# Optimization experiments

Measured on AMD Instinct MI355X. Metric: run time of the kernel, lower is better.

Reference implementation:

```python
"""One inference step (DEPTH=2 layers) of a hybrid decoder trunk, run for a prompt group and a sample group with the same weights.

Layer pattern: even layers = [Mamba-2 SSD heads | sliding-window GQA heads with sinks] as parallel head groups behind one combined input projection and one output projection; odd layers = LongNet-style dilated sliding-window attention (3 (window, dilation) head groups merged by softmax denominators). Every layer: pre-RMSNorm mixer + residual, pre-RMSNorm squared-ReLU MLP + residual. Final RMSNorm.

Inputs:
  x_prompt (BATCH, SEQ, D_MODEL), positions 0..SEQ-1
  x_sample (DEC_BATCH, DEC_SEQ, D_MODEL), positions PAST_LEN..PAST_LEN+DEC_SEQ-1
  state_conv  (N_EVEN, DEC_BATCH, SSD_CONV-1, CONV_DIM)   last pre-conv x/B/C rows
  state_ssm   (N_EVEN, DEC_BATCH, SSD_HEADS, SSD_HEADDIM, SSD_STATE)
  cache_swa_k/v (N_EVEN, DEC_BATCH, min(SWA_WINDOW, PAST_LEN), SWA_KV, HEAD_DIM)  rotated keys / values
  cache_dil_k/v (N_ODD, DEC_BATCH, min(DIL_MAX_WINDOW, PAST_LEN), DIL_KV, HEAD_DIM)
  weights (see setup_inputs)
Output tuple:
  y_prompt (BATCH, SEQ, D_MODEL), y_sample (DEC_BATCH, DEC_SEQ, D_MODEL),
  p_conv (N_EVEN, BATCH, SSD_CONV-1, CONV_DIM), p_ssm (N_EVEN, BATCH, SSD_HEADS, SSD_HEADDIM, SSD_STATE),
  p_swa_k, p_swa_v (N_EVEN, BATCH, min(SWA_WINDOW, SEQ), SWA_KV, HEAD_DIM),
  p_dil_k, p_dil_v (N_ODD, BATCH, min(DIL_MAX_WINDOW, SEQ), DIL_KV, HEAD_DIM),
  s_conv (N_EVEN, DEC_BATCH, SSD_CONV-1, CONV_DIM), s_ssm (N_EVEN, DEC_BATCH, SSD_HEADS, SSD_HEADDIM, SSD_STATE),
  s_swa_k, s_swa_v (N_EVEN, DEC_BATCH, DEC_SEQ, SWA_KV, HEAD_DIM)   new rows,
  s_dil_k, s_dil_v (N_ODD, DEC_BATCH, DEC_SEQ, DIL_KV, HEAD_DIM)    new rows.
"""
import math
import jax, jax.numpy as jnp
from jax import lax
import numpy as np

D_MODEL = 2048
BATCH = 1
SEQ = 8192
DEPTH = 2
DEC_BATCH = 128
DEC_SEQ = 4
PAST_LEN = 8192

N_EVEN = (DEPTH + 1) // 2
N_ODD = DEPTH // 2
HEAD_DIM = 64
ROT_DIM = HEAD_DIM // 4
ROPE_THETA = 500000.0
NORM_EPS = 1e-5
BAND = 128

SSD_HEADDIM = 64
SSD_INNER = D_MODEL
SSD_HEADS = SSD_INNER // SSD_HEADDIM
SSD_GROUPS = 4
SSD_STATE = 128
SSD_CONV = 4
SSD_CHUNK = 128
CONV_DIM = SSD_INNER + 2 * SSD_GROUPS * SSD_STATE

SWA_WINDOW = 128
SWA_HEADS = D_MODEL // HEAD_DIM
SWA_KV = 8
SWA_REP = SWA_HEADS // SWA_KV

DIL_PATTERNS = ((128, 1), (512, 4), (2048, 16))
N_DIL = len(DIL_PATTERNS)
DIL_HEADS = D_MODEL // HEAD_DIM
DIL_KV = 8
DIL_REP = DIL_HEADS // DIL_KV
DIL_MAX_WINDOW = max(w for w, _ in DIL_PATTERNS)

MLP_HIDDEN = 4 * D_MODEL

E_SIZES = (SSD_INNER, CONV_DIM, SSD_HEADS, SWA_HEADS * HEAD_DIM, SWA_KV * HEAD_DIM, SWA_KV * HEAD_DIM)
E_IN = sum(E_SIZES)
E_OUT = SSD_INNER + SWA_HEADS * HEAD_DIM
O_SIZES = (N_DIL * DIL_HEADS * HEAD_DIM, DIL_KV * HEAD_DIM, DIL_KV * HEAD_DIM)
O_IN = sum(O_SIZES)
O_OUT = DIL_HEADS * HEAD_DIM


F32 = jnp.float32


def split_cols(a, sizes):
    idx = np.cumsum(sizes)[:-1].tolist()
    return jnp.split(a, idx, axis=-1)


def rmsnorm(x, g):
    xf = x.astype(F32)
    y = xf * lax.rsqrt(jnp.mean(xf * xf, axis=-1, keepdims=True) + NORM_EPS)
    return (y * g.astype(F32)).astype(x.dtype)


def rope(x, pos):
    half = ROT_DIM // 2
    inv_freq = jnp.exp(jnp.arange(half, dtype=F32) * (-math.log(ROPE_THETA) / half))
    ang = pos.astype(F32)[:, None] * inv_freq[None, :]
    cos = jnp.cos(ang)[None, :, None, :]
    sin = jnp.sin(ang)[None, :, None, :]
    xr = x[..., :ROT_DIM].astype(F32)
    x1, x2 = xr[..., :half], xr[..., half:]
    rot = jnp.concatenate([x1 * cos - x2 * sin, x2 * cos + x1 * sin], axis=-1).astype(x.dtype)
    return jnp.concatenate([rot, x[..., ROT_DIM:]], axis=-1)


def attn_probs(s, mask, sink):
    s = jnp.where(mask, s, -jnp.inf)
    m = jnp.max(s, axis=-1, keepdims=True)
    if sink is not None:
        sk = sink.astype(F32)[:, :, None, None]
        m = jnp.maximum(m, sk)
    e = jnp.exp(s - m)
    denom = jnp.sum(e, axis=-1, keepdims=True)
    if sink is not None:
        denom = denom + jnp.exp(sk - m)
    return e / denom, (m + jnp.log(denom))[..., 0]


def band_attention(q, k, v, max_dist, sink=None):
    b, n, g, r, hd = q.shape
    nb = -(-n // BAND)
    pad = nb * BAND - n
    qb = jnp.pad(q, ((0, 0), (0, pad), (0, 0), (0, 0), (0, 0))).reshape(b, nb, BAND, g, r, hd)
    kp = jnp.pad(k, ((0, 0), (BAND, pad), (0, 0), (0, 0))).reshape(b, nb + 1, BAND, g, hd)
    vp = jnp.pad(v, ((0, 0), (BAND, pad), (0, 0), (0, 0))).reshape(b, nb + 1, BAND, g, hd)
    kb = jnp.concatenate([kp[:, :-1], kp[:, 1:]], axis=2)
    vb = jnp.concatenate([vp[:, :-1], vp[:, 1:]], axis=2)
    qi = jnp.arange(BAND)[:, None]
    kj = jnp.arange(2 * BAND)[None, :] - BAND
    dist = qi - kj
    start = (jnp.arange(nb) * BAND)[:, None, None]
    mask = (dist >= 0) & (dist <= max_dist) & (start + kj >= 0)
    s = jnp.einsum('bcqgrd,bckgd->bcgrqk', qb, kb).astype(F32) * (hd ** -0.5)
    p, lse = attn_probs(s, mask[None, :, None, None], sink)
    o = jnp.einsum('bcgrqk,bckgd->bcqgrd', p.astype(v.dtype), vb).reshape(b, nb * BAND, g, r, hd)[:, :n]
    lse = jnp.transpose(lse, (0, 1, 4, 2, 3)).reshape(b, nb * BAND, g, r)[:, :n]
    return o, lse


def window_attention_cached(q, k_new, v_new, k_prev, v_prev, start_pos, sink):
    T = q.shape[1]
    Lb = k_prev.shape[1]
    kc = jnp.concatenate([k_prev.astype(k_new.dtype), k_new], axis=1)
    vc = jnp.concatenate([v_prev.astype(v_new.dtype), v_new], axis=1)
    qpos = start_pos + jnp.arange(T)
    kpos = start_pos - Lb + jnp.arange(Lb + T)
    dist = qpos[:, None] - kpos[None, :]
    mask = (dist >= 0) & (dist < SWA_WINDOW)
    s = jnp.einsum('btgrd,bkgd->bgrtk', q, kc).astype(F32) * (HEAD_DIM ** -0.5)
    p, _ = attn_probs(s, mask, sink)
    return jnp.einsum('bgrtk,bkgd->btgrd', p.astype(vc.dtype), vc)


def dilated_prompt(q, k, v, dil, max_dist):
    b, L = q.shape[:2]
    n = L // dil
    def to_res(a):
        return jnp.swapaxes(a.reshape((b, n, dil) + a.shape[2:]), 1, 2).reshape((b * dil, n) + a.shape[2:])
    def from_res(a):
        return jnp.swapaxes(a.reshape((b, dil, n) + a.shape[2:]), 1, 2).reshape((b, L) + a.shape[2:])
    o, lse = band_attention(to_res(q), to_res(k), to_res(v), max_dist)
    return from_res(o), from_res(lse)


def dilated_cached(q, k_new, v_new, k_prev, v_prev, window, dil):
    T = q.shape[1]
    Lb = k_prev.shape[1]
    nk = window // dil + 1
    j = Lb + jnp.arange(T)[:, None] - dil * jnp.arange(nk)[None, :]
    valid = j >= 0
    sel = (j < Lb)[None, :, :, None, None]
    jp = jnp.clip(j, 0, Lb - 1)
    jn = jnp.clip(j - Lb, 0, T - 1)
    kg = jnp.where(sel, k_prev[:, jp].astype(k_new.dtype), k_new[:, jn])
    vg = jnp.where(sel, v_prev[:, jp].astype(v_new.dtype), v_new[:, jn])
    s = jnp.einsum('btgrd,btkgd->bgrtk', q, kg).astype(F32) * (HEAD_DIM ** -0.5)
    p, lse = attn_probs(s, valid[None, None, None], None)
    o = jnp.einsum('bgrtk,btkgd->btgrd', p.astype(vg.dtype), vg)
    return o, jnp.transpose(lse, (0, 3, 1, 2))


def ssd_scan(x, dt, a, bm, cm, h0):
    b, L, H, P = x.shape
    G, N = bm.shape[2], bm.shape[3]
    R = H // G
    Q = min(SSD_CHUNK, L)
    nc = -(-L // Q)
    pad = nc * Q - L
    def chunks(t, tail):
        t = jnp.pad(t.astype(F32), ((0, 0), (0, pad)) + ((0, 0),) * (t.ndim - 2))
        return t.reshape((b, nc, Q) + tail)
    xc = chunks(x, (G, R, P))
    dtc = chunks(dt, (G, R))
    bc = chunks(bm, (G, N))
    cc = chunks(cm, (G, N))
    la = dtc * a.reshape(G, R)
    acs = jnp.cumsum(la, axis=2)
    xdt = xc * dtc[..., None]
    acs_t = jnp.moveaxis(acs, 2, -1)
    seg = acs_t[..., :, None] - acs_t[..., None, :]
    causal = jnp.tril(jnp.ones((Q, Q), dtype=bool))
    decay = jnp.exp(jnp.where(causal, seg, -jnp.inf))
    cb = jnp.einsum('bclgn,bcsgn->bcgls', cc, bc)
    y_diag = jnp.einsum('bcgrls,bcsgrp->bclgrp', cb[:, :, :, None] * decay, xdt)
    to_end = jnp.exp(acs[:, :, -1:] - acs)
    states = jnp.einsum('bclgn,bclgr,bclgrp->bcgrpn', bc, to_end, xdt)
    chunk_decay = jnp.exp(acs[:, :, -1])
    def step(h, inp):
        st, dec = inp
        return h * dec[..., None, None] + st, h
    h_last, h_in = lax.scan(step, h0.astype(F32).reshape(b, G, R, P, N),
                            (jnp.moveaxis(states, 1, 0), jnp.moveaxis(chunk_decay, 1, 0)))
    h_in = jnp.moveaxis(h_in, 0, 1)
    y_off = jnp.einsum('bclgn,bcgrpn,bclgr->bclgrp', cc, h_in, jnp.exp(acs))
    y = (y_diag + y_off).reshape(b, nc * Q, H, P)[:, :L]
    return y, h_last.reshape(b, H, P, N)


def ssd_branch(z, xbc, dt_raw, conv_prev, ssm_prev, conv_w, conv_b, dt_bias, a_log, d_skip, gate_norm):
    b, L, _ = xbc.shape
    xp = jnp.concatenate([conv_prev.astype(xbc.dtype), xbc], axis=1)
    acc = conv_b
    for i in range(SSD_CONV):
        acc = acc + xp[:, i:i + L] * conv_w[i]
    xbc_c = jax.nn.silu(acc)
    new_conv = xp[:, L:]
    xs, bm, cm = split_cols(xbc_c, (SSD_INNER, SSD_GROUPS * SSD_STATE, SSD_GROUPS * SSD_STATE))
    dt = jax.nn.softplus(dt_raw.astype(F32) + dt_bias.astype(F32))
    a = -jnp.exp(a_log.astype(F32))
    xh = xs.reshape(b, L, SSD_HEADS, SSD_HEADDIM)
    y, h_last = ssd_scan(xh, dt, a, bm.reshape(b, L, SSD_GROUPS, SSD_STATE),
                         cm.reshape(b, L, SSD_GROUPS, SSD_STATE), ssm_prev)
    y = y + d_skip.astype(F32)[:, None] * xh.astype(F32)
    y = y.reshape(b, L, SSD_INNER) * jax.nn.silu(z.astype(F32))
    yg = y.reshape(b, L, SSD_GROUPS, SSD_INNER // SSD_GROUPS)
    yg = yg * lax.rsqrt(jnp.mean(yg * yg, axis=-1, keepdims=True) + NORM_EPS)
    y = yg.reshape(b, L, SSD_INNER) * gate_norm.astype(F32)
    return y.astype(z.dtype), new_conv, h_last


def even_mixer(x, start_pos, conv_prev, ssm_prev, k_prev, v_prev, w_in, conv_w, conv_b,
               dt_bias, a_log, d_skip, gate_norm, sinks, w_out):
    b, L, _ = x.shape
    z, xbc, dt_raw, q, k, v = split_cols(x @ w_in, E_SIZES)
    ssd_out, new_conv, new_ssm = ssd_branch(z, xbc, dt_raw, conv_prev, ssm_prev, conv_w, conv_b,
                                            dt_bias, a_log, d_skip, gate_norm)
    pos = start_pos + jnp.arange(L)
    q = rope(q.reshape(b, L, SWA_HEADS, HEAD_DIM), pos).reshape(b, L, SWA_KV, SWA_REP, HEAD_DIM)
    k = rope(k.reshape(b, L, SWA_KV, HEAD_DIM), pos)
    v = v.reshape(b, L, SWA_KV, HEAD_DIM)
    sink = sinks.reshape(SWA_KV, SWA_REP)
    if k_prev is None:
        att, _ = band_attention(q, k, v, SWA_WINDOW - 1, sink)
        keep = min(SWA_WINDOW, L)
        k_out, v_out = k[:, L - keep:], v[:, L - keep:]
    else:
        att = window_attention_cached(q, k, v, k_prev, v_prev, start_pos, sink)
        k_out, v_out = k, v
    mixed = jnp.concatenate([ssd_out, att.reshape(b, L, SWA_HEADS * HEAD_DIM).astype(ssd_out.dtype)], axis=-1)
    return mixed @ w_out, new_conv, new_ssm, k_out, v_out


def odd_mixer(x, start_pos, k_prev, v_prev, w_in, w_out):
    b, L, _ = x.shape
    q, k, v = split_cols(x @ w_in, O_SIZES)
    pos = start_pos + jnp.arange(L)
    q = rope(q.reshape(b, L, N_DIL * DIL_HEADS, HEAD_DIM), pos).reshape(b, L, N_DIL, DIL_KV, DIL_REP, HEAD_DIM)
    k = rope(k.reshape(b, L, DIL_KV, HEAD_DIM), pos)
    v = v.reshape(b, L, DIL_KV, HEAD_DIM)
    outs, lses = [], []
    for gi, (window, dil) in enumerate(DIL_PATTERNS):
        if k_prev is None:
            o, lse = dilated_prompt(q[:, :, gi], k, v, dil, window // dil)
        else:
            o, lse = dilated_cached(q[:, :, gi], k, v, k_prev, v_prev, window, dil)
        outs.append(o)
        lses.append(lse)
    wts = jax.nn.softmax(jnp.stack(lses), axis=0)
    merged = jnp.einsum('nbtgr,nbtgrd->btgrd', wts, jnp.stack(outs).astype(F32))
    y = merged.reshape(b, L, DIL_HEADS * HEAD_DIM).astype(x.dtype) @ w_out
    if k_prev is None:
        keep = min(DIL_MAX_WINDOW, L)
        k_out, v_out = k[:, L - keep:], v[:, L - keep:]
    else:
        k_out, v_out = k, v
    return y, k_out, v_out


def sq_relu_mlp(x, w1, w2):
    return jnp.square(jax.nn.relu(x @ w1)) @ w2


def run_trunk(x, start_pos, conv_prev, ssm_prev, swa_k_prev, swa_v_prev, dil_k_prev, dil_v_prev,
              norm_mix, norm_mlp, e_w_in, e_conv_w, e_conv_b, e_dt_bias, e_a_log, e_d_skip,
              e_gate_norm, e_sinks, e_w_out, o_w_in, o_w_out, mlp_w1, mlp_w2, norm_final):
    b = x.shape[0]
    cached = conv_prev is not None
    convs, ssms, swa_ks, swa_vs, dil_ks, dil_vs = [], [], [], [], [], []
    h = x
    for layer in range(DEPTH):
        hn = rmsnorm(h, norm_mix[layer])
        if layer % 2 == 0:
            e = layer // 2
            if cached:
                cp, sp, kp, vp = conv_prev[e], ssm_prev[e], swa_k_prev[e], swa_v_prev[e]
            else:
                cp = jnp.zeros((b, SSD_CONV - 1, CONV_DIM), x.dtype)
                sp = jnp.zeros((b, SSD_HEADS, SSD_HEADDIM, SSD_STATE), F32)
                kp, vp = None, None
            y, c_new, s_new, k_new, v_new = even_mixer(
                hn, start_pos, cp, sp, kp, vp, e_w_in[e], e_conv_w[e], e_conv_b[e], e_dt_bias[e],
                e_a_log[e], e_d_skip[e], e_gate_norm[e], e_sinks[e], e_w_out[e])
            convs.append(c_new)
            ssms.append(s_new)
            swa_ks.append(k_new)
            swa_vs.append(v_new)
        else:
            o = layer // 2
            kp = dil_k_prev[o] if cached else None
            vp = dil_v_prev[o] if cached else None
            y, k_new, v_new = odd_mixer(hn, start_pos, kp, vp, o_w_in[o], o_w_out[o])
            dil_ks.append(k_new)
            dil_vs.append(v_new)
        h = h + y
        h = h + sq_relu_mlp(rmsnorm(h, norm_mlp[layer]), mlp_w1[layer], mlp_w2[layer])
    return (rmsnorm(h, norm_final), jnp.stack(convs), jnp.stack(ssms), jnp.stack(swa_ks),
            jnp.stack(swa_vs), jnp.stack(dil_ks), jnp.stack(dil_vs))


def setup_inputs(seed: int = 0) -> dict:
    key = jax.random.key(seed)
    ks = jax.random.split(key, 24)
    def nrm(k, shape, scale):
        return jax.random.normal(k, shape, F32) * scale
    buf_swa = min(SWA_WINDOW, PAST_LEN)
    buf_dil = min(DIL_MAX_WINDOW, PAST_LEN)
    dt0 = jnp.exp(jax.random.uniform(ks[13], (N_EVEN, SSD_HEADS), F32, math.log(1e-3), math.log(1e-1)))
    dt_bias = dt0 + jnp.log(-jnp.expm1(-dt0))
    a_log = jnp.log(jax.random.uniform(ks[14], (N_EVEN, SSD_HEADS), F32, 1.0, 16.0))
    return {
        'x_prompt': nrm(ks[0], (BATCH, SEQ, D_MODEL), 1.0),
        'x_sample': nrm(ks[1], (DEC_BATCH, DEC_SEQ, D_MODEL), 1.0),
        'state_conv': nrm(ks[2], (N_EVEN, DEC_BATCH, SSD_CONV - 1, CONV_DIM), 1.0),
        'state_ssm': nrm(ks[3], (N_EVEN, DEC_BATCH, SSD_HEADS, SSD_HEADDIM, SSD_STATE), 0.1),
        'cache_swa_k': nrm(ks[4], (N_EVEN, DEC_BATCH, buf_swa, SWA_KV, HEAD_DIM), 1.0),
        'cache_swa_v': nrm(ks[5], (N_EVEN, DEC_BATCH, buf_swa, SWA_KV, HEAD_DIM), 1.0),
        'cache_dil_k': nrm(ks[6], (N_ODD, DEC_BATCH, buf_dil, DIL_KV, HEAD_DIM), 1.0),
        'cache_dil_v': nrm(ks[7], (N_ODD, DEC_BATCH, buf_dil, DIL_KV, HEAD_DIM), 1.0),
        'norm_mix': 1.0 + nrm(ks[8], (DEPTH, D_MODEL), 0.02),
        'norm_mlp': 1.0 + nrm(ks[9], (DEPTH, D_MODEL), 0.02),
        'e_w_in': nrm(ks[10], (N_EVEN, D_MODEL, E_IN), D_MODEL ** -0.5),
        'e_conv_w': nrm(ks[11], (N_EVEN, SSD_CONV, CONV_DIM), SSD_CONV ** -0.5),
        'e_conv_b': nrm(ks[12], (N_EVEN, CONV_DIM), 0.02),
        'e_dt_bias': dt_bias,
        'e_a_log': a_log,
        'e_d_skip': 1.0 + nrm(ks[15], (N_EVEN, SSD_HEADS), 0.02),
        'e_gate_norm': 1.0 + nrm(ks[16], (N_EVEN, SSD_INNER), 0.02),
        'e_sinks': nrm(ks[17], (N_EVEN, SWA_HEADS), 0.5),
        'e_w_out': nrm(ks[18], (N_EVEN, E_OUT, D_MODEL), E_OUT ** -0.5),
        'o_w_in': nrm(ks[19], (N_ODD, D_MODEL, O_IN), D_MODEL ** -0.5),
        'o_w_out': nrm(ks[20], (N_ODD, O_OUT, D_MODEL), O_OUT ** -0.5),
        'mlp_w1': nrm(ks[21], (DEPTH, D_MODEL, MLP_HIDDEN), D_MODEL ** -0.5),
        'mlp_w2': nrm(ks[22], (DEPTH, MLP_HIDDEN, D_MODEL), MLP_HIDDEN ** -0.5),
        'norm_final': 1.0 + nrm(ks[23], (D_MODEL,), 0.02),
    }


def reference(x_prompt, x_sample, state_conv, state_ssm, cache_swa_k, cache_swa_v, cache_dil_k, cache_dil_v,
              norm_mix, norm_mlp, e_w_in, e_conv_w, e_conv_b, e_dt_bias, e_a_log, e_d_skip, e_gate_norm,
              e_sinks, e_w_out, o_w_in, o_w_out, mlp_w1, mlp_w2, norm_final):
    weights = (norm_mix, norm_mlp, e_w_in, e_conv_w, e_conv_b, e_dt_bias, e_a_log, e_d_skip, e_gate_norm,
               e_sinks, e_w_out, o_w_in, o_w_out, mlp_w1, mlp_w2, norm_final)
    y_prompt, p_conv, p_ssm, p_swa_k, p_swa_v, p_dil_k, p_dil_v = run_trunk(
        x_prompt, 0, None, None, None, None, None, None, *weights)
    y_sample, s_conv, s_ssm, s_swa_k, s_swa_v, s_dil_k, s_dil_v = run_trunk(
        x_sample, PAST_LEN, state_conv, state_ssm, cache_swa_k, cache_swa_v, cache_dil_k, cache_dil_v, *weights)
    return (y_prompt, y_sample, p_conv, p_ssm, p_swa_k, p_swa_v, p_dil_k, p_dil_v,
            s_conv, s_ssm, s_swa_k, s_swa_v, s_dil_k, s_dil_v)
```

## Files before the change

### kernel.hip

```cpp
#include <hip/hip_runtime.h>
#include <cstdio>
#include <cstdint>

#define GAS __attribute__((address_space(1)))
#define LAS __attribute__((address_space(3)))
typedef unsigned short bf16;
typedef unsigned v4u __attribute__((ext_vector_type(4)));
typedef unsigned v2u __attribute__((ext_vector_type(2)));
typedef float f32x2 __attribute__((ext_vector_type(2)));
typedef float f32x4 __attribute__((ext_vector_type(4)));
typedef float f32x16 __attribute__((ext_vector_type(16)));
typedef short bf16x8 __attribute__((ext_vector_type(8)));
typedef short s16x4 __attribute__((ext_vector_type(4)));
typedef __bf16 bf16x2_t __attribute__((ext_vector_type(2)));
typedef GAS unsigned gu32;
#define RLX_AGENT __ATOMIC_RELAXED, __HIP_MEMORY_SCOPE_AGENT
#define DI __device__ __forceinline__

DI unsigned pk2(float lo, float hi) { f32x2 v = {lo, hi}; bf16x2_t b = __builtin_convertvector(v, bf16x2_t); return __builtin_bit_cast(unsigned, b); }
DI float bflo(unsigned u) { return __uint_as_float(u << 16); }
DI float bfhi(unsigned u) { return __uint_as_float(u & 0xffff0000u); }
DI float wave_sum(float v) {
#pragma unroll
    for (int o = 1; o < 64; o <<= 1) v += __shfl_xor(v, o);
    return v;
}
DI int crow(int reg, int h) { return (reg & 3) + 8 * (reg >> 2) + 4 * h; }
#define MFMA32(a, b, c) __builtin_amdgcn_mfma_f32_32x32x16_bf16((a), (b), (c), 0, 0, 0)
DI s16x4 trr(const LAS unsigned char* p) { return __builtin_bit_cast(s16x4, __builtin_amdgcn_ds_read_tr16_b64_v4i16((LAS s16x4*)p)); }
DI bf16x8 cat8(s16x4 lo, s16x4 hi) { return __builtin_shufflevector(lo, hi, 0, 1, 2, 3, 4, 5, 6, 7); }
DI bf16x8 pack8(float a0, float a1, float a2, float a3, float a4, float a5, float a6, float a7) {
    v4u p; p.x = pk2(a0, a1); p.y = pk2(a2, a3); p.z = pk2(a4, a5); p.w = pk2(a6, a7); return __builtin_bit_cast(bf16x8, p);
}
DI float fexp2(float x) { return __builtin_amdgcn_exp2f(x); }
DI float fexp(float x) { return __builtin_amdgcn_exp2f(x * 1.4426950408889634f); }
DI float sigmoidf_(float x) { return 1.0f / (1.0f + fexp(-x)); }
DI float siluf_(float x) { return x * sigmoidf_(x); }
DI float softplusf_(float x) { return x > 20.f ? x : log1pf(__expf(x)); }

namespace pg8 {
#define PG8_LAS __attribute__((address_space(3)))
typedef unsigned short bf16_t;
typedef short bf16x8 __attribute__((ext_vector_type(8)));
typedef float f32x4 __attribute__((ext_vector_type(4)));
typedef unsigned u32x4 __attribute__((ext_vector_type(4)));
constexpr int BM = 256, BK = 64, HALF = 128, HTB = HALF * BK * 2  , STAGE_BYTES = 8 * HTB, NXCD = 8, WGM = 8;

__host__ __device__ __forceinline__ int lds_byte(int r, int c) { const int st = (r >> 4) * 2 + (c >> 5), rr = r & 15, cc = c & 31, ob = rr * 64 + cc * 2; return st * 1024 + (ob ^ (((ob >> 9) & 1) << 5)); }
__host__ __device__ __forceinline__ void stage_rc(int b, int& R, int& C) { const int st = b / 1024, sb = b % 1024, swz = sb ^ (((sb >> 9) & 1) << 5); R = (st >> 1) * 16 + swz / 64; C = (st & 1) * 32 + (swz % 64) / 2; }
__host__ __device__ __forceinline__ int perm32(int rho) { const int n = rho >> 4, i = rho & 15; return 8 * (i >> 2) + 4 * n + (i & 3); }

struct Unit { int pm, pn, k0, nt; };
struct Gemm { const bf16_t* A; const bf16_t* Bt; int M, N, K; };

struct StaticOrder {
    int nM, nN, nwg, G, c, ntf;
    __host__ __device__ void init(int M, int N, int G_, int c_, int K_) { nM = M / BM; nN = N / BM; nwg = nM * nN; G = G_; c = c_; ntf = K_ / BK; }
    __host__ __device__ bool next(int i, Unit& u) const {
        const long L = (long)i * G + c; if (L >= nwg) return false;
        int wgid = (int)L; { const int q = nwg / NXCD, r = nwg % NXCD, xcd = wgid % NXCD, off = wgid / NXCD; wgid = (xcd < r ? xcd * (q + 1) : r * (q + 1) + (xcd - r) * q) + off; }
        const int nig = WGM * nN, gid = wgid / nig, fm = gid * WGM, gsz = (nM - fm) < WGM ? (nM - fm) : WGM;
        u.pm = fm + ((wgid % nig) % gsz); u.pn = (wgid % nig) / gsz; u.k0 = 0; u.nt = ntf; return true;
    }
    __device__ __forceinline__ void a_ready(const Unit&) const {}
    __device__ __forceinline__ void done(const Unit&) const {}
};

template <class Epi, class Sched, bool ALIGN_EPI = false, bool SP2 = false>
__device__ __forceinline__ void gemm_phase(PG8_LAS unsigned char* lds, const Gemm g, const Sched& S, const Epi& E) {
    const int tid = threadIdx.x, wid = __builtin_amdgcn_readfirstlane(tid >> 6), lane = tid & 63, wr = wid >> 2, wc = wid & 3, fr = lane & 15, fq = lane >> 4;
    const int K = g.K;
    unsigned voffA[2], voffB[2];
#pragma unroll
    for (int i = 0; i < 2; ++i) { int R, C; stage_rc(tid * 16 + i * 8192, R, C); const int Rb = Epi::PERM ? ((R & ~31) + perm32(R & 31)) : R;
        voffA[i] = (unsigned)(R * K + C) * 2u; voffB[i] = (unsigned)(Rb * K + C) * 2u; }
    const size_t kstep = (size_t)(BK * 2);
    const size_t hstep = (size_t)HALF * K * 2;
    const size_t tstep = 2 * hstep;
    const unsigned ldsw = (unsigned)wid * 1024u;
    const int aoff = lds_byte(wr * 64 + fr, fq * 8), boff = lds_byte(wc * 32 + fr, fq * 8);
#define PG8_SA(b, h) (((b) * 2 + (h)) * HTB)
#define PG8_SB(b, h) ((4 + (b) * 2 + (h)) * HTB)
#define PG8_STAGE(bufoff, gbase, voff) do { _Pragma("unroll") for (int _i = 0; _i < 2; ++_i) \
        __builtin_amdgcn_global_load_lds((const unsigned*)((const char*)(gbase) + (voff)[_i]), (PG8_LAS unsigned*)(lds + (bufoff) + ldsw + _i * 8192), 16, 0, 0); } while (0)
#define PG8_LDA(dst, b, h) do { _Pragma("unroll") for (int m = 0; m < 4; ++m) _Pragma("unroll") for (int k = 0; k < 2; ++k) dst[m][k] = *(const PG8_LAS bf16x8*)(lds + PG8_SA(b, h) + aoff + m * 2048 + k * 1024); } while (0)
#define PG8_LDB(dst, b, h) do { _Pragma("unroll") for (int n = 0; n < 2; ++n) _Pragma("unroll") for (int k = 0; k < 2; ++k) dst[n][k] = *(const PG8_LAS bf16x8*)(lds + PG8_SB(b, h) + boff + n * 2048 + k * 1024); } while (0)
#define PG8_MMA(ai, bj, At, Bt) do { __builtin_amdgcn_s_setprio(1); _Pragma("unroll") for (int m = 0; m < 4; ++m) _Pragma("unroll") for (int n = 0; n < 2; ++n) _Pragma("unroll") for (int k = 0; k < 2; ++k) \
        acc[ai][bj][m][n] = __builtin_amdgcn_mfma_f32_16x16x32_bf16(Bt[n][k], At[m][k], acc[ai][bj][m][n], 0, 0, 0); __builtin_amdgcn_s_setprio(0); } while (0)
#define PG8_WAIT_V(n) asm volatile("s_waitcnt vmcnt(" #n ")" ::: "memory")
#define PG8_WAIT_L(n) asm volatile("s_waitcnt lgkmcnt(" #n ")" ::: "memory")
#define PG8_BAR __builtin_amdgcn_s_barrier()
#define PG8_SCHED __builtin_amdgcn_sched_barrier(0)
    Unit cur, nxt; int ui = 0;
    if (!S.next(0, cur)) return;
    f32x4 acc[2][2][4][2];
#pragma unroll
    for (int a = 0; a < 2; ++a)
#pragma unroll
        for (int b = 0; b < 2; ++b)
#pragma unroll
            for (int m = 0; m < 4; ++m)
#pragma unroll
                for (int n = 0; n < 2; ++n) acc[a][b][m][n] = (f32x4){0.f, 0.f, 0.f, 0.f};
    bf16x8 At[4][2], B0[2][2], B1[2][2];
    const char* cA = (const char*)g.A + (size_t)cur.pm * tstep + (size_t)cur.k0 * 2; const char* cB = (const char*)g.Bt + (size_t)cur.pn * tstep + (size_t)cur.k0 * 2;
    S.a_ready(cur);
    if constexpr (SP2) {
        PG8_STAGE(PG8_SB(0, 0), cB, voffB); PG8_STAGE(PG8_SB(0, 1), cB + hstep, voffB); PG8_STAGE(PG8_SA(0, 0), cA, voffA); PG8_STAGE(PG8_SA(0, 1), cA + hstep, voffA);
        if (wr == 1) PG8_BAR;
        PG8_WAIT_V(2); PG8_BAR;
        PG8_STAGE(PG8_SB(1, 0), cB + kstep, voffB); PG8_STAGE(PG8_SA(1, 0), cA + kstep, voffA); PG8_STAGE(PG8_SB(1, 1), cB + hstep + kstep, voffB);
        PG8_WAIT_V(6); PG8_BAR;
    } else {
        PG8_STAGE(PG8_SB(0, 0), cB, voffB); PG8_STAGE(PG8_SA(0, 0), cA, voffA); PG8_STAGE(PG8_SB(0, 1), cB + hstep, voffB); PG8_STAGE(PG8_SA(0, 1), cA + hstep, voffA);
        if (wr == 1) PG8_BAR;
        PG8_WAIT_V(4); PG8_BAR;
        PG8_STAGE(PG8_SB(1, 0), cB + kstep, voffB); PG8_STAGE(PG8_SA(1, 0), cA + kstep, voffA); PG8_STAGE(PG8_SB(1, 1), cB + hstep + kstep, voffB);
        PG8_WAIT_V(6); PG8_BAR;
    }
    for (;;) {
        const bool has_next = S.next(ui + 1, nxt);
        const char* nA = has_next ? (const char*)g.A + (size_t)nxt.pm * tstep + (size_t)nxt.k0 * 2 : cA; const char* nB = has_next ? (const char*)g.Bt + (size_t)nxt.pn * tstep + (size_t)nxt.k0 * 2 : cB;
        const int nt = cur.nt;
        for (int t = 0; t < nt; t += 2) {
            const bool last = (t == nt - 2);
            const char* a1 = cA + (size_t)(t + 1) * kstep;
            const char* a2 = last ? nA : cA + (size_t)(t + 2) * kstep; const char* b2 = last ? nB : cB + (size_t)(t + 2) * kstep;
            const char* a3 = a2 + kstep; const char* b3 = b2 + kstep;
            if (last && has_next) S.a_ready(nxt);
            if constexpr (SP2) {
            PG8_LDB(B0, 0, 0); PG8_LDB(B1, 0, 1); PG8_SCHED; PG8_LDA(At, 0, 0); PG8_STAGE(PG8_SA(1, 1), a1 + hstep, voffA);
            PG8_WAIT_V(8); PG8_WAIT_L(0); PG8_BAR; PG8_MMA(0, 0, At, B0); PG8_MMA(0, 1, At, B1); PG8_BAR; PG8_SCHED;
            PG8_LDA(At, 0, 1); PG8_STAGE(PG8_SB(0, 0), b2, voffB); PG8_STAGE(PG8_SB(0, 1), b2 + hstep, voffB); PG8_STAGE(PG8_SA(0, 0), a2, voffA);
            PG8_WAIT_V(8); PG8_WAIT_L(0); PG8_BAR; PG8_MMA(1, 0, At, B0); PG8_MMA(1, 1, At, B1); PG8_BAR; PG8_SCHED;
            PG8_LDB(B0, 1, 0); PG8_LDB(B1, 1, 1); PG8_SCHED; PG8_LDA(At, 1, 0); PG8_STAGE(PG8_SA(0, 1), a2 + hstep, voffA);
            PG8_WAIT_V(8); PG8_WAIT_L(0); PG8_BAR; PG8_MMA(0, 0, At, B0); PG8_MMA(0, 1, At, B1); PG8_BAR; PG8_SCHED;
            PG8_LDA(At, 1, 1); PG8_STAGE(PG8_SB(1, 0), b3, voffB); PG8_STAGE(PG8_SB(1, 1), b3 + hstep, voffB); PG8_STAGE(PG8_SA(1, 0), a3, voffA);
            PG8_WAIT_V(8); PG8_WAIT_L(0); PG8_BAR; PG8_MMA(1, 0, At, B0); PG8_MMA(1, 1, At, B1); PG8_BAR; PG8_SCHED;
            } else {
            PG8_LDB(B0, 0, 0); PG8_SCHED; PG8_LDA(At, 0, 0); PG8_STAGE(PG8_SA(1, 1), a1 + hstep, voffA);
            PG8_WAIT_L(8); PG8_BAR; PG8_WAIT_L(0); PG8_MMA(0, 0, At, B0); PG8_BAR; PG8_SCHED;
            PG8_LDB(B1, 0, 1); PG8_STAGE(PG8_SB(0, 0), b2, voffB);
            PG8_BAR; PG8_WAIT_L(0); PG8_MMA(0, 1, At, B1); PG8_BAR;
            PG8_LDA(At, 0, 1); PG8_STAGE(PG8_SA(0, 0), a2, voffA);
            PG8_BAR; PG8_WAIT_L(0); PG8_MMA(1, 0, At, B0); PG8_BAR; PG8_SCHED;
            PG8_STAGE(PG8_SB(0, 1), b2 + hstep, voffB);
            PG8_WAIT_V(6); PG8_BAR; PG8_MMA(1, 1, At, B1); PG8_BAR;
            PG8_LDB(B0, 1, 0); PG8_SCHED; PG8_LDA(At, 1, 0); PG8_STAGE(PG8_SA(0, 1), a2 + hstep, voffA);
            PG8_WAIT_L(8); PG8_BAR; PG8_WAIT_L(0); PG8_MMA(0, 0, At, B0); PG8_BAR; PG8_SCHED;
            PG8_LDB(B1, 1, 1); PG8_STAGE(PG8_SB(1, 0), b3, voffB);
            PG8_BAR; PG8_WAIT_L(0); PG8_MMA(0, 1, At, B1); PG8_BAR;
            PG8_LDA(At, 1, 1); PG8_STAGE(PG8_SA(1, 0), a3, voffA);
            PG8_BAR; PG8_WAIT_L(0); PG8_MMA(1, 0, At, B0); PG8_BAR; PG8_SCHED;
            PG8_STAGE(PG8_SB(1, 1), b3 + hstep, voffB);
            PG8_WAIT_V(6); PG8_BAR; PG8_MMA(1, 1, At, B1); PG8_BAR;
            }
        }
        if constexpr (ALIGN_EPI) { if (wr == 0) PG8_BAR; }
        if constexpr (!Epi::AFTER_DRAIN) { E(acc, cur, wr, wc, fr, fq); S.done(cur); }
        if (!has_next) break;
#pragma unroll
        for (int a = 0; a < 2; ++a)
#pragma unroll
            for (int b = 0; b < 2; ++b)
#pragma unroll
                for (int m = 0; m < 4; ++m)
#pragma unroll
                    for (int n = 0; n < 2; ++n) acc[a][b][m][n] = (f32x4){0.f, 0.f, 0.f, 0.f};
        cur = nxt; cA = nA; cB = nB; ++ui;
        if constexpr (ALIGN_EPI) { if (wr == 1) PG8_BAR; }
    }
    PG8_WAIT_V(0);
    if constexpr (!ALIGN_EPI) { if (wr == 0) PG8_BAR; }
    PG8_BAR;
    if constexpr (Epi::AFTER_DRAIN) { E.fused(acc, cur, wr, wc, fr, fq, lds, wid, lane); S.done(cur); }
#undef PG8_SA
#undef PG8_SB
#undef PG8_STAGE
#undef PG8_LDA
#undef PG8_LDB
#undef PG8_MMA
#undef PG8_WAIT_V
#undef PG8_WAIT_L
#undef PG8_BAR
#undef PG8_SCHED
}
}

constexpr int NWAVES = 8, NTHR = 512;
constexpr int DM = 2048, MP = 8192, MS = 512, MROWS = MP + MS;
constexpr int N1 = 8448, N5 = 7168, FF = 8192, KMIX = 4096;
constexpr int C_Z = 0, C_XBC = 2048, C_Q = 5120, C_K = 7168, C_V = 7680, C_DT = 8192;
constexpr int O_Q = 0, O_K = 6144, O_V = 6656;
constexpr int CONVD = 3072;
constexpr float EPS = 1e-5f;
constexpr int NPH = 18;
#ifndef MK_ONE_LAUNCH
#define MK_ONE_LAUNCH 1
#endif

constexpr size_t OUT_YP = 0, OUT_YS = OUT_YP + (size_t)MP * DM, OUT_PCONV = OUT_YS + (size_t)MS * DM, OUT_PSSM = OUT_PCONV + 3 * CONVD,
    OUT_PSWAK = OUT_PSSM + 32 * 64 * 128, OUT_PSWAV = OUT_PSWAK + 128 * 512, OUT_PDILK = OUT_PSWAV + 128 * 512, OUT_PDILV = OUT_PDILK + 2048 * 512,
    OUT_SCONV = OUT_PDILV + 2048 * 512, OUT_SSSM = OUT_SCONV + 128 * 3 * CONVD, OUT_SSWAK = OUT_SSSM + (size_t)128 * 32 * 64 * 128,
    OUT_SSWAV = OUT_SSWAK + 512 * 512, OUT_SDILK = OUT_SSWAV + 512 * 512, OUT_SDILV = OUT_SDILK + 512 * 512, OUT_END = OUT_SDILV + 512 * 512;

constexpr size_t MiB = 1u << 20;
constexpr size_t WS_CTL = 0, CTL_ZERO_BYTES = 1 * MiB;
constexpr size_t WS_ROPE = 1 * MiB, WS_DT = 2 * MiB, WS_CD = 4 * MiB, WS_LSE = 5 * MiB;
constexpr size_t WS_W1T = 16 * MiB, WS_W2T = 50 * MiB, WS_WM1T = 66 * MiB, WS_WM2T = 130 * MiB, WS_W5T = 194 * MiB, WS_W6T = 222 * MiB;
constexpr size_t WS_XN = 230 * MiB, WS_P1 = 264 * MiB, WS_XC = 405 * MiB, WS_ST = 453 * MiB, WS_HIN = 517 * MiB, WS_MIX = 549 * MiB, WS_H = 617 * MiB;
constexpr size_t WS_U = 685 * MiB, WS_P5 = 821 * MiB, WS_O3 = 940 * MiB, WS_MRG = 1042 * MiB, WS_PART = 1076 * MiB, WS_END = 1140 * MiB;
static_assert(WS_W1T + (size_t)N1 * DM * 2 <= WS_W2T && WS_P1 + (size_t)MROWS * N1 * 2 <= WS_XC && WS_U + (size_t)MROWS * FF * 2 <= WS_P5 && WS_P5 + (size_t)MROWS * N5 * 2 <= WS_O3 && WS_O3 + (size_t)3 * MROWS * DM * 2 <= WS_MRG, "ws map");
constexpr int CW_TMO = 0, CW_BAR = 4096;

constexpr int LDS_BYTES = 163840 - 1024;
constexpr int MISC_OFF = LDS_BYTES - 256;

#define XB_TMO      128
#define XB_XCNT(j)  (256  + 64 * (j))
#define XB_XSUB(j)  (1280 + 64 * (j))
#define XB_XGEN(j)  (2304 + 64 * (j))
#define XB_TOP      3328
#define XB_TOPGEN   3392
#define XCD_BAR_WORDS 3456
#define XB_SPIN_CAP (1u << 18)

__device__ __forceinline__ unsigned xb_ld(unsigned* p)              { return __hip_atomic_load(p, __ATOMIC_RELAXED, __HIP_MEMORY_SCOPE_AGENT); }
__device__ __forceinline__ unsigned xb_add(unsigned* p, unsigned v) { return __hip_atomic_fetch_add(p, v, __ATOMIC_RELAXED, __HIP_MEMORY_SCOPE_AGENT); }
__device__ __forceinline__ unsigned xb_xcc_id() { return (unsigned)__builtin_amdgcn_s_getreg((3 << 11) | 20) & 0xFu; }
#define XB_SPIN(cond, bar) do { unsigned _sp = 0; while (cond) { __builtin_amdgcn_s_sleep(1); \
    if ((++_sp & 255u) == 0u) { if (xb_ld(&(bar)[XB_TMO])) break; if (_sp > XB_SPIN_CAP) { atomicAdd(&(bar)[XB_TMO], 1u); break; } } } } while (0)

struct XcdBarrier {
    unsigned* bar; unsigned x;
    volatile LAS unsigned* st;
};

__device__ __forceinline__ XcdBarrier xcd_barrier_post(unsigned* bar, volatile LAS unsigned* st) {
    XcdBarrier b; b.bar = bar; b.x = xb_xcc_id(); b.st = st;
    if (threadIdx.x == 0) (void)xb_add(&bar[XB_XCNT(b.x)], 1u);
    return b;
}
__device__ __forceinline__ void xcd_barrier_complete(unsigned* bar, unsigned x, unsigned& nloc, unsigned& nx) {
    const unsigned G = gridDim.x * gridDim.y * gridDim.z;
    unsigned sum, cnt, mine, sp = 0u;
    for (;;) {
        sum = 0u; cnt = 0u; mine = 0u;
#pragma unroll
        for (unsigned j = 0; j < 16; ++j) { const unsigned c = xb_ld(&bar[XB_XCNT(j)]); sum += c; cnt += (c > 0u) ? 1u : 0u; mine = (j == x) ? c : mine; }
        if (sum == G) break;
        __builtin_amdgcn_s_sleep(1);
        if ((++sp & 255u) == 0u) { if (xb_ld(&bar[XB_TMO])) break; if (sp > XB_SPIN_CAP) { atomicAdd(&bar[XB_TMO], 1u); break; } }
    }
    nloc = mine > 0u ? mine : 1u; nx = cnt > 0u ? cnt : 1u;
}

__device__ __forceinline__ void xcd_barrier(const XcdBarrier& b) {
    asm volatile("s_waitcnt vmcnt(0)" ::: "memory");
    __syncthreads();
    if (threadIdx.x == 0) {
        unsigned* bar = b.bar;
        __builtin_amdgcn_s_waitcnt(0);
        unsigned nloc = b.st[0], nx = b.st[1];
        if (nloc == 0u) { xcd_barrier_complete(bar, b.x, nloc, nx); b.st[0] = nloc; b.st[1] = nx; }
        const unsigned old = xb_add(&bar[XB_XSUB(b.x)], 1u);
        const unsigned gen = old / nloc;
        if (old + 1u == (gen + 1u) * nloc) {
            __builtin_amdgcn_fence(__ATOMIC_RELEASE, "agent");
            asm volatile("s_waitcnt vmcnt(0)" ::: "memory");
            const unsigned og = xb_add(&bar[XB_TOP], 1u);
            const unsigned tg = og / nx;
            if (og + 1u == (tg + 1u) * nx) xb_add(&bar[XB_TOPGEN], 1u);
            else XB_SPIN(xb_ld(&bar[XB_TOPGEN]) == tg, bar);
            __builtin_amdgcn_fence(__ATOMIC_ACQUIRE, "agent");
            xb_add(&bar[XB_XGEN(b.x)], 1u);
            asm volatile("s_waitcnt vmcnt(0)" ::: "memory");
        } else {
            XB_SPIN(xb_ld(&bar[XB_XGEN(b.x)]) == gen, bar);
            __builtin_amdgcn_fence(__ATOMIC_ACQUIRE, "agent");
            asm volatile("s_waitcnt vmcnt(0)" ::: "memory");
        }
    }
    __syncthreads();
}

namespace pg8 {
DI void st_bf16x8(bf16* p, f32x4 v0, f32x4 v1) { v4u w; w.x = pk2(v0[0], v0[1]); w.y = pk2(v0[2], v0[3]); w.z = pk2(v1[0], v1[1]); w.w = pk2(v1[2], v1[3]); *(v4u*)p = w; }
DI void st_f32x8(float* p, f32x4 v0, f32x4 v1) { *(f32x4*)p = v0; *(f32x4*)(p + 4) = v1; }
DI int row_pos(int r) { return r < MP ? r : MP + (r & 3); }
DI void rope8(f32x4& v0, f32x4& v1, const float* rope, int pos, int fq) {
    f32x4 o0, o1;
#pragma unroll
    for (int e = 0; e < 4; ++e) { o0[e] = __shfl_xor(v0[e], 16); o1[e] = __shfl_xor(v1[e], 16); }
    if (fq < 2) {
        const f32x4 c0 = *(const f32x4*)(rope + pos * 16), c1 = *(const f32x4*)(rope + pos * 16 + 4), s0 = *(const f32x4*)(rope + pos * 16 + 8), s1 = *(const f32x4*)(rope + pos * 16 + 12);
        const float sg = fq == 0 ? -1.f : 1.f;
        v0 = v0 * c0 + (o0 * s0) * sg; v1 = v1 * c1 + (o1 * s1) * sg;
    }
}
struct EpiProj1 {
    static constexpr bool PERM = true, AFTER_DRAIN = false;
    bf16* P1; float* DT; const float* rope; float* out;
    DI void operator()(const f32x4 (&acc)[2][2][4][2], const Unit& u, int wr, int wc, int fr, int fq) const {
        const int pn = u.pn, row0 = u.pm * BM + wr * 64 + fr;
        if (pn == 32) {
            if (wc == 0) {
#pragma unroll
                for (int ai = 0; ai < 2; ++ai)
#pragma unroll
                    for (int m = 0; m < 4; ++m) { const int r = row0 + ai * HALF + m * 16; st_f32x8(DT + (size_t)r * 32 + 8 * fq, acc[ai][0][m][0], acc[ai][0][m][1]); }
            }
            return;
        }
        const bool dorope = (pn >= 20 && pn < 30) && ((wc & 1) == 0);
#pragma unroll
        for (int ai = 0; ai < 2; ++ai)
#pragma unroll
            for (int m = 0; m < 4; ++m) {
                const int r = row0 + ai * HALF + m * 16, pos = row_pos(r);
#pragma unroll
                for (int bj = 0; bj < 2; ++bj) {
                    const int cb = pn * BM + bj * HALF + wc * 32 + 8 * fq;
                    f32x4 v0 = acc[ai][bj][m][0], v1 = acc[ai][bj][m][1];
                    if (dorope) rope8(v0, v1, rope, pos, fq);
                    st_bf16x8(P1 + (size_t)r * N1 + cb, v0, v1);
                    if (u.pm >= 31) {
                        if (pn >= 8 && pn < 20) {
                            const int c = cb - C_XBC;
                            if (r >= MP - 3 && r < MP) st_f32x8(out + OUT_PCONV + (size_t)(r - (MP - 3)) * CONVD + c, v0, v1);
                            if (r >= MP) { const int t = (r - MP) & 3, b = (r - MP) >> 2; if (t >= 1) st_f32x8(out + OUT_SCONV + ((size_t)b * 3 + (t - 1)) * CONVD + c, v0, v1); }
                        } else if (pn >= 28 && pn < 30) {
                            const int c = cb - C_K;
                            if (r >= MP - 128 && r < MP) st_f32x8(out + OUT_PSWAK + (size_t)(r - (MP - 128)) * 512 + c, v0, v1);
                            if (r >= MP) st_f32x8(out + OUT_SSWAK + (size_t)(r - MP) * 512 + c, v0, v1);
                        } else if (pn >= 30) {
                            const int c = cb - C_V;
                            if (r >= MP - 128 && r < MP) st_f32x8(out + OUT_PSWAV + (size_t)(r - (MP - 128)) * 512 + c, v0, v1);
                            if (r >= MP) st_f32x8(out + OUT_SSWAV + (size_t)(r - MP) * 512 + c, v0, v1);
                        }
                    }
                }
            }
    }
};
struct EpiProj5 {
    static constexpr bool PERM = true, AFTER_DRAIN = false;
    bf16* P5; const float* rope; float* out;
    DI void operator()(const f32x4 (&acc)[2][2][4][2], const Unit& u, int wr, int wc, int fr, int fq) const {
        const int pn = u.pn, row0 = u.pm * BM + wr * 64 + fr;
        const bool dorope = (pn < 26) && ((wc & 1) == 0);
#pragma unroll
        for (int ai = 0; ai < 2; ++ai)
#pragma unroll
            for (int m = 0; m < 4; ++m) {
                const int r = row0 + ai * HALF + m * 16, pos = row_pos(r);
#pragma unroll
                for (int bj = 0; bj < 2; ++bj) {
                    const int cb = pn * BM + bj * HALF + wc * 32 + 8 * fq;
                    f32x4 v0 = acc[ai][bj][m][0], v1 = acc[ai][bj][m][1];
                    if (dorope) rope8(v0, v1, rope, pos, fq);
                    st_bf16x8(P5 + (size_t)r * N5 + cb, v0, v1);
                    if (u.pm >= 24 && pn >= 24) {
                        const bool isk = pn < 26; const int c = cb - (isk ? O_K : O_V);
                        if (r >= MP - 2048 && r < MP) st_f32x8(out + (isk ? OUT_PDILK : OUT_PDILV) + (size_t)(r - (MP - 2048)) * 512 + c, v0, v1);
                        if (r >= MP) st_f32x8(out + (isk ? OUT_SDILK : OUT_SDILV) + (size_t)(r - MP) * 512 + c, v0, v1);
                    }
                }
            }
    }
};
struct SplitOrder {
    StaticOrder P; int K;
    DI void init(int G_, int c_, int K_) { P.init(MP, DM, G_, c_, K_); K = K_; }
    DI bool next(int i, Unit& u) const {
        const int L = i * P.G + P.c; if (L >= 512) return false;
        if (L < 256) { const int q = L / P.G; StaticOrder T = P; T.c = L - q * P.G; return T.next(q, u); }
        const int s = L - 256, unit = s >> 4, sl = s & 15; u.pm = 32 + (unit >> 3); u.pn = unit & 7; u.k0 = sl * (K / 16); u.nt = K / 16 / BK; return true;
    }
    DI void a_ready(const Unit&) const {}
    DI void done(const Unit&) const {}
};
struct EpiRes {
    static constexpr bool PERM = true, AFTER_DRAIN = false;
    const float* resP; float* H; float* PART;
    DI void operator()(const f32x4 (&acc)[2][2][4][2], const Unit& u, int wr, int wc, int fr, int fq) const {
        const int row0 = u.pm * BM + wr * 64 + fr;
        if (u.pm >= 32) {
            float* pb = PART + (size_t)(u.k0 / (u.nt * BK)) * MS * DM;
#pragma unroll
            for (int ai = 0; ai < 2; ++ai)
#pragma unroll
                for (int m = 0; m < 4; ++m) {
                    const int r = row0 + ai * HALF + m * 16 - MP;
#pragma unroll
                    for (int bj = 0; bj < 2; ++bj) st_f32x8(pb + (size_t)r * DM + u.pn * BM + bj * HALF + wc * 32 + 8 * fq, acc[ai][bj][m][0], acc[ai][bj][m][1]);
                }
            return;
        }
#pragma unroll
        for (int ai = 0; ai < 2; ++ai)
#pragma unroll
            for (int m = 0; m < 4; ++m) {
                const int r = row0 + ai * HALF + m * 16;
                const float* rp = resP + (size_t)r * DM;
#pragma unroll
                for (int bj = 0; bj < 2; ++bj) {
                    const int cb = u.pn * BM + bj * HALF + wc * 32 + 8 * fq;
                    const f32x4 a0 = *(const f32x4*)(rp + cb), a1 = *(const f32x4*)(rp + cb + 4);
                    st_f32x8(H + (size_t)r * DM + cb, acc[ai][bj][m][0] + a0, acc[ai][bj][m][1] + a1);
                }
            }
    }
};
struct EpiSq {
    static constexpr bool PERM = true, AFTER_DRAIN = false;
    bf16* U;
    DI void operator()(const f32x4 (&acc)[2][2][4][2], const Unit& u, int wr, int wc, int fr, int fq) const {
        const int row0 = u.pm * BM + wr * 64 + fr;
#pragma unroll
        for (int ai = 0; ai < 2; ++ai)
#pragma unroll
            for (int m = 0; m < 4; ++m) {
                const int r = row0 + ai * HALF + m * 16;
#pragma unroll
                for (int bj = 0; bj < 2; ++bj) {
                    const int cb = u.pn * BM + bj * HALF + wc * 32 + 8 * fq;
                    f32x4 v0 = acc[ai][bj][m][0], v1 = acc[ai][bj][m][1];
#pragma unroll
                    for (int e = 0; e < 4; ++e) { const float a = fmaxf(v0[e], 0.f), b = fmaxf(v1[e], 0.f); v0[e] = a * a; v1[e] = b * b; }
                    st_bf16x8(U + (size_t)r * FF + cb, v0, v1);
                }
            }
    }
};
}

struct Frame {
    LAS unsigned char* lds;
    int tid, lane, wave, G, bid;
    const float* const* in; float* out; unsigned char* ws;
};
#define LDS_WAIT() asm volatile("s_waitcnt lgkmcnt(0)" ::: "memory")

DI void transpose_item(const float* W, int N, bf16* WT, int K, int k0, int n0, int drow0, LAS float* scr, int lane) {
#pragma unroll 8
    for (int i = 0; i < 32; ++i) { const int kk = 2 * i + (lane >> 5); scr[kk * 33 + (lane & 31)] = W[(size_t)(k0 + kk) * N + n0 + (lane & 31)]; }
    LDS_WAIT(); asm volatile("" ::: "memory");
    const int c = lane & 7;
#pragma unroll
    for (int j = 0; j < 4; ++j) { const int n = (lane >> 3) + 8 * j; const LAS float* s = scr + (8 * c) * 33 + n;
        v4u o; o.x = pk2(s[0 * 33], s[1 * 33]); o.y = pk2(s[2 * 33], s[3 * 33]); o.z = pk2(s[4 * 33], s[5 * 33]); o.w = pk2(s[6 * 33], s[7 * 33]);
        *(GAS v4u*)(WT + (size_t)(drow0 + n) * K + k0 + 8 * c) = o; }
    LDS_WAIT(); asm volatile("" ::: "memory");
}
DI int remap_w1(int n) { return n < 5120 ? n : (n < 5152 ? n - 5120 + C_DT : n - 32); }
DI void rms_row_bf16(const float* xrow, const float* g, bf16* orow, int lane) {
    const GAS f32x4* xr = (const GAS f32x4*)xrow + lane;
    f32x4 v[8]; float s = 0.f;
#pragma unroll
    for (int j = 0; j < 8; ++j) { v[j] = xr[64 * j]; s += (v[j].x * v[j].x + v[j].y * v[j].y) + (v[j].z * v[j].z + v[j].w * v[j].w); }
    const float rs = 1.0f / sqrtf(wave_sum(s) * (1.f / DM) + EPS);
    const GAS f32x4* gr = (const GAS f32x4*)g + lane;
    GAS v2u* o8 = (GAS v2u*)orow + lane;
#pragma unroll
    for (int j = 0; j < 8; ++j) { const f32x4 gg = gr[64 * j]; v2u o; o.x = pk2(v[j].x * rs * gg.x, v[j].y * rs * gg.y); o.y = pk2(v[j].z * rs * gg.z, v[j].w * rs * gg.w); o8[64 * j] = o; }
}
DI void rms_row_f32(const float* xrow, const float* g, float* orow, int lane) {
    const GAS f32x4* xr = (const GAS f32x4*)xrow + lane;
    f32x4 v[8]; float s = 0.f;
#pragma unroll
    for (int j = 0; j < 8; ++j) { v[j] = xr[64 * j]; s += (v[j].x * v[j].x + v[j].y * v[j].y) + (v[j].z * v[j].z + v[j].w * v[j].w); }
    const float rs = 1.0f / sqrtf(wave_sum(s) * (1.f / DM) + EPS);
    const GAS f32x4* gr = (const GAS f32x4*)g + lane;
    GAS f32x4* o = (GAS f32x4*)orow + lane;
#pragma unroll
    for (int j = 0; j < 8; ++j) { const f32x4 gg = gr[64 * j]; o[64 * j] = v[j] * rs * gg; }
}
template <bool F32OUT>
DI void norm_sample_rows(Frame& F, float* HS, const float* g, bf16* XNS, float* OUTS) {
    LAS float* red = (LAS float*)F.lds;
    const float* PART = (const float*)(F.ws + WS_PART);
    for (int rp = F.bid; rp < MS / 2; rp += F.G) {
        const int row = 2 * rp + (F.wave >> 2), col = (F.wave & 3) * 512 + 4 * F.lane;
        float* hrow = HS + (size_t)row * DM; const float* prow = PART + (size_t)row * DM;
        f32x4 v0 = *(const GAS f32x4*)(hrow + col), v1 = *(const GAS f32x4*)(hrow + col + 256);
#pragma unroll
        for (int s = 0; s < 16; ++s) { v0 += *(const GAS f32x4*)(prow + (size_t)s * MS * DM + col); v1 += *(const GAS f32x4*)(prow + (size_t)s * MS * DM + col + 256); }
        *(GAS f32x4*)(hrow + col) = v0; *(GAS f32x4*)(hrow + col + 256) = v1;
        float ss = (v0.x * v0.x + v0.y * v0.y) + (v0.z * v0.z + v0.w * v0.w) + (v1.x * v1.x + v1.y * v1.y) + (v1.z * v1.z + v1.w * v1.w);
        ss = wave_sum(ss);
        __syncthreads();
        if (F.lane == 0) red[F.wave] = ss;
        __syncthreads();
        const int w0 = F.wave & 4; const float tot = (red[w0] + red[w0 + 1]) + (red[w0 + 2] + red[w0 + 3]);
        const float rs = 1.0f / sqrtf(tot * (1.f / DM) + EPS);
        const f32x4 g0 = *(const f32x4*)(g + col), g1 = *(const f32x4*)(g + col + 256);
        if (F32OUT) { *(GAS f32x4*)(OUTS + (size_t)row * DM + col) = v0 * rs * g0; *(GAS f32x4*)(OUTS + (size_t)row * DM + col + 256) = v1 * rs * g1; }
        else { v2u a, b; a.x = pk2(v0.x * rs * g0.x, v0.y * rs * g0.y); a.y = pk2(v0.z * rs * g0.z, v0.w * rs * g0.w); b.x = pk2(v1.x * rs * g1.x, v1.y * rs * g1.y); b.y = pk2(v1.z * rs * g1.z, v1.w * rs * g1.w);
            *(GAS v2u*)(XNS + (size_t)row * DM + col) = a; *(GAS v2u*)(XNS + (size_t)row * DM + col + 256) = b; }
    }
}
DI void norm_phase(Frame& F, const float* HP, float* HS, const float* g, bf16* XN, bool partials) {
    const int gw = F.bid * NWAVES + F.wave, NGW = F.G * NWAVES;
    if (partials) norm_sample_rows<false>(F, HS, g, XN + (size_t)MP * DM, nullptr);
    const int mend = partials ? MP : MROWS;
    for (int m = gw; m < mend; m += NGW) rms_row_bf16(m < MP ? HP + (size_t)m * DM : HS + (size_t)(m - MP) * DM, g, XN + (size_t)m * DM, F.lane);
}

DI void p0_prologue(Frame& F) {
    LAS float* scr = (LAS float*)(F.lds + F.wave * 16384);
    const int gw = F.bid * NWAVES + F.wave, NGW = F.G * NWAVES, lane = F.lane;
    unsigned char* ws = F.ws;
    constexpr int I0 = 32 * 257, I1 = 64 * 64, I2 = 32 * 256, I4 = 128 * 64, I6 = 32 * 224, I7 = 32 * 64;
    constexpr int NITEMS = I0 + I1 + 2 * I2 + 2 * I4 + I6 + I7;
    for (int it = gw; it < NITEMS; it += NGW) {
        int r = it;
        if (r < I0) { const int kb = r / 257, nb = r % 257; transpose_item(F.in[10], 8224, (bf16*)(ws + WS_W1T), 2048, 64 * kb, 32 * nb, remap_w1(32 * nb), scr, lane); continue; } r -= I0;
        if (r < I1) { const int kb = r / 64, nb = r % 64; transpose_item(F.in[18], 2048, (bf16*)(ws + WS_W2T), 4096, 64 * kb, 32 * nb, 32 * nb, scr, lane); continue; } r -= I1;
        if (r < 2 * I2) { const int l = r / I2, q = r % I2, kb = q / 256, nb = q % 256; transpose_item(F.in[21] + (size_t)l * 2048 * 8192, 8192, (bf16*)(ws + WS_WM1T) + (size_t)l * 8192 * 2048, 2048, 64 * kb, 32 * nb, 32 * nb, scr, lane); continue; } r -= 2 * I2;
        if (r < 2 * I4) { const int l = r / I4, q = r % I4, kb = q / 64, nb = q % 64; transpose_item(F.in[22] + (size_t)l * 8192 * 2048, 2048, (bf16*)(ws + WS_WM2T) + (size_t)l * 2048 * 8192, 8192, 64 * kb, 32 * nb, 32 * nb, scr, lane); continue; } r -= 2 * I4;
        if (r < I6) { const int kb = r / 224, nb = r % 224; transpose_item(F.in[19], 7168, (bf16*)(ws + WS_W5T), 2048, 64 * kb, 32 * nb, 32 * nb, scr, lane); continue; } r -= I6;
        { const int kb = r / 64, nb = r % 64; transpose_item(F.in[20], 2048, (bf16*)(ws + WS_W6T), 2048, 64 * kb, 32 * nb, 32 * nb, scr, lane); }
    }
    { GAS v4u* z = (GAS v4u*)((bf16*)(ws + WS_W1T) + (size_t)8224 * 2048); const int n16 = 224 * 2048 * 2 / 16;
      for (int i = F.bid * NTHR + F.tid; i < n16; i += F.G * NTHR) z[i] = (v4u){0u, 0u, 0u, 0u}; }
    { float* rope = (float*)(ws + WS_ROPE);
      for (int i = F.bid * NTHR + F.tid; i < 8196 * 8; i += F.G * NTHR) {
          const int pos = i >> 3, k = i & 7;
          const double invf = k == 0 ? 1.0 : k == 1 ? 0.193922758102417 : k == 2 ? 0.03760603442788124 : k == 3 ? 0.007292666472494602 : k == 4 ? 0.0014142136787995696 : k == 5 ? 0.00027424818836152554 : k == 6 ? 5.318298644851893e-05 : 1.031338433676865e-05;
          const float angf = (float)pos * (float)invf;
          const double rev = (double)angf * 0.15915494309189535;
          const float fr = (float)(rev - __builtin_rint(rev));
          rope[pos * 16 + k] = __builtin_amdgcn_cosf(fr); rope[pos * 16 + 8 + k] = __builtin_amdgcn_sinf(fr);
      } }
    { const GAS f32x4* src = (const GAS f32x4*)F.in[1]; GAS f32x4* dst = (GAS f32x4*)((float*)(ws + WS_H) + (size_t)MP * DM);
      for (int i = F.bid * NTHR + F.tid; i < MS * DM / 4; i += F.G * NTHR) dst[i] = src[i]; }
    norm_phase(F, F.in[0], (float*)F.in[1], F.in[8], (bf16*)(ws + WS_XN), false);
}

constexpr int AT_KSTR = 144;
constexpr int AT_K = 0, AT_V = 256 * AT_KSTR;
template <bool SINK>
DI void attn_prompt_unit(Frame& F, const bf16* QKV, int ld, int qcol0, int kcol, int vcol, int dil, int rho, int cb, int maxd,
                         const float* sink4, bf16* O, int ldo, int ocol0, float* lse, int hq0) {
    LAS unsigned char* lds = F.lds;
    const int tid = F.tid, lane = F.lane, wave = F.wave, r = lane & 31, h = lane >> 5;
    __syncthreads();
#pragma unroll
    for (int i = 0; i < 4; ++i) {
        const int c = tid + NTHR * i, row = c >> 3, ch = c & 7;
        const int mk = 128 * (cb - 1) + row;
        v4u kv = (v4u){0u, 0u, 0u, 0u}, vv = (v4u){0u, 0u, 0u, 0u};
        if (mk >= 0) { const size_t t = (size_t)mk * dil + rho; kv = *(const GAS v4u*)(QKV + t * ld + kcol + 8 * ch); vv = *(const GAS v4u*)(QKV + t * ld + vcol + 8 * ch); }
        *(LAS v4u*)(lds + AT_K + row * AT_KSTR + ch * 16) = kv;
        *(LAS v4u*)(lds + AT_V + (ch >> 2) * 16384 + row * 64 + (ch & 3) * 16) = vv;
    }
    __syncthreads();
    const int g4 = (lane >> 4) & 1, q4 = (lane & 15) >> 2, p4 = lane & 3;
#pragma unroll 1
    for (int jb = wave; jb < 16; jb += 8) {
        const int qt = jb & 3, rep = jb >> 2;
        const int mq = 128 * cb + 32 * qt + r; const size_t tq = (size_t)mq * dil + rho;
        bf16x8 qf[4];
        { const bf16* qp = QKV + tq * ld + qcol0 + rep * 64 + 8 * h;
#pragma unroll
          for (int ks = 0; ks < 4; ++ks) qf[ks] = *(const GAS bf16x8*)(qp + 16 * ks); }
        f32x16 X[5];
#pragma unroll
        for (int kt = 0; kt < 5; ++kt) {
#pragma unroll
            for (int e = 0; e < 16; ++e) X[kt][e] = 0.f;
#pragma unroll
            for (int ks = 0; ks < 4; ++ks) {
                const bf16x8 kf = *(const LAS bf16x8*)(lds + AT_K + (32 * qt + 32 * kt + r) * AT_KSTR + (16 * ks + 8 * h) * 2);
                X[kt] = MFMA32(kf, qf[ks], X[kt]);
            }
            __builtin_amdgcn_sched_barrier(0);
        }
        const float NEG = -3.0e38f;
        float mx = NEG;
#pragma unroll
        for (int kt = 0; kt < 5; ++kt)
#pragma unroll
            for (int e = 0; e < 16; ++e) {
                const int jw = 32 * kt + crow(e, h), dist = 128 + r - jw;
                const bool ok = (dist >= 0) && (dist <= maxd) && (cb > 0 || (32 * qt + jw) >= 128);
                X[kt][e] = ok ? X[kt][e] : NEG;
                mx = fmaxf(mx, X[kt][e]);
            }
        mx = fmaxf(mx, __shfl_xor(mx, 32));
        float msc = mx * 0.125f; float sk = 0.f;
        if (SINK) { sk = sink4[rep]; msc = fmaxf(msc, sk); }
        const float c1 = 0.125f * 1.4426950408889634f, c2 = msc * 1.4426950408889634f;
        float den = 0.f;
#pragma unroll
        for (int kt = 0; kt < 5; ++kt)
#pragma unroll
            for (int e = 0; e < 16; ++e) { const float p = fexp2(X[kt][e] * c1 - c2); X[kt][e] = p; den += p; }
        den += __shfl_xor(den, 32);
        if (SINK) den += fexp2((sk - msc) * 1.4426950408889634f);
        f32x16 Oa[2];
#pragma unroll
        for (int d = 0; d < 2; ++d)
#pragma unroll
            for (int e = 0; e < 16; ++e) Oa[d][e] = 0.f;
#pragma unroll
        for (int kt = 0; kt < 5; ++kt)
#pragma unroll
            for (int s = 0; s < 2; ++s) {
                const bf16x8 pf = pack8(X[kt][8 * s], X[kt][8 * s + 1], X[kt][8 * s + 2], X[kt][8 * s + 3], X[kt][8 * s + 4], X[kt][8 * s + 5], X[kt][8 * s + 6], X[kt][8 * s + 7]);
                const int krow0 = 32 * qt + 32 * kt + 16 * s + 4 * h + q4;
#pragma unroll
                for (int d = 0; d < 2; ++d) {
                    const LAS unsigned char* vp = lds + AT_V + d * 16384 + krow0 * 64 + 32 * g4 + 8 * p4;
                    const bf16x8 vf = cat8(trr(vp), trr(vp + 8 * 64));
                    Oa[d] = MFMA32(vf, pf, Oa[d]);
                }
                __builtin_amdgcn_sched_barrier(0);
            }
        const float inv = 1.0f / den;
        bf16* op = O + tq * ldo + ocol0 + rep * 64;
#pragma unroll
        for (int d = 0; d < 2; ++d)
#pragma unroll
            for (int rq = 0; rq < 4; ++rq) {
                v2u w; w.x = pk2(Oa[d][4 * rq] * inv, Oa[d][4 * rq + 1] * inv); w.y = pk2(Oa[d][4 * rq + 2] * inv, Oa[d][4 * rq + 3] * inv);
                *(GAS v2u*)(op + 32 * d + 8 * rq + 4 * h) = w;
            }
        if (lse != nullptr && h == 0) lse[tq * 32 + hq0 + rep] = msc + __logf(den);
    }
}

DI void attn_sample_swa_unit(Frame& F, int b, int g) {
    LAS float* Ks = (LAS float*)F.lds;
    LAS float* Vs = Ks + 132 * 65;
    LAS float* Qs = Vs + 132 * 64;
    LAS float* Ps = Qs + 16 * 64;
    const int tid = F.tid;
    const bf16* P1 = (const bf16*)(F.ws + WS_P1);
    const float* ck = F.in[4] + (size_t)b * 128 * 512 + g * 64; const float* cv = F.in[5] + (size_t)b * 128 * 512 + g * 64;
    __syncthreads();
    for (int i = tid; i < 132 * 64; i += NTHR) {
        const int j = i >> 6, d = i & 63; float kk, vv;
        if (j < 128) { kk = ck[(size_t)j * 512 + d]; vv = cv[(size_t)j * 512 + d]; }
        else { const size_t row = (size_t)(MP + 4 * b + (j - 128)) * N1; kk = bflo(P1[row + C_K + g * 64 + d]); vv = bflo(P1[row + C_V + g * 64 + d]); }
        Ks[j * 65 + d] = kk; Vs[j * 64 + d] = vv;
    }
    for (int i = tid; i < 16 * 64; i += NTHR) { const int qr = i >> 6, d = i & 63, rep = qr >> 2, t = qr & 3;
        Qs[i] = bflo(P1[(size_t)(MP + 4 * b + t) * N1 + C_Q + (4 * g + rep) * 64 + d]); }
    __syncthreads();
    const int qr = tid >> 5, ln = tid & 31, rep = qr >> 2, t = qr & 3;
    float sc[5]; float mx = -3.0e38f;
#pragma unroll
    for (int i = 0; i < 5; ++i) {
        const int j = ln + 32 * i; float s = -3.0e38f;
        if (j < 132) {
            const bool ok = j < 128 ? (j > t) : ((j - 128) <= t);
            if (ok) { float a = 0.f;
#pragma unroll 16
                for (int d = 0; d < 64; ++d) a += Qs[qr * 64 + d] * Ks[j * 65 + d];
                s = a * 0.125f; }
        }
        sc[i] = s; mx = fmaxf(mx, s);
    }
#pragma unroll
    for (int o = 1; o < 32; o <<= 1) mx = fmaxf(mx, __shfl_xor(mx, o));
    const float sk = F.in[17][4 * g + rep]; mx = fmaxf(mx, sk);
    float den = 0.f;
#pragma unroll
    for (int i = 0; i < 5; ++i) { const float p = sc[i] > -1.0e38f ? fexp(sc[i] - mx) : 0.f; sc[i] = p; den += p; }
#pragma unroll
    for (int o = 1; o < 32; o <<= 1) den += __shfl_xor(den, o);
    den += fexp(sk - mx);
    const float inv = 1.0f / den;
#pragma unroll
    for (int i = 0; i < 5; ++i) { const int j = ln + 32 * i; if (j < 132) Ps[qr * 136 + j] = sc[i] * inv; }
    __syncthreads();
    float o0 = 0.f, o1 = 0.f;
    for (int j = 0; j < 132; ++j) { const float p = Ps[qr * 136 + j]; o0 += p * Vs[j * 64 + 2 * ln]; o1 += p * Vs[j * 64 + 2 * ln + 1]; }
    bf16* MIX = (bf16*)(F.ws + WS_MIX);
    *(GAS unsigned*)(MIX + (size_t)(MP + 4 * b + t) * KMIX + 2048 + (4 * g + rep) * 64 + 2 * ln) = pk2(o0, o1);
}

constexpr int SD_ROWS = 516, SD_KSTR = 144, SD_K = 0, SD_V = SD_ROWS * SD_KSTR, SD_VH = SD_ROWS * 64, SD_OB = SD_V + 2 * SD_VH, SD_LB = SD_OB + 3 * 16 * 64 * 4;
DI void attn_sample_dil_unit(Frame& F, int b, int g) {
    LAS unsigned char* lds = F.lds;
    LAS float* Ob = (LAS float*)(lds + SD_OB);
    LAS float* Lb = (LAS float*)(lds + SD_LB);
    const int tid = F.tid, wave = F.wave, lane = F.lane, r = lane & 31, h = lane >> 5;
    const bf16* P5 = (const bf16*)(F.ws + WS_P5);
    const float* ck = F.in[6] + (size_t)b * 2048 * 512 + g * 64; const float* cv = F.in[7] + (size_t)b * 2048 * 512 + g * 64;
    const int g4 = (lane >> 4) & 1, q4 = (lane & 15) >> 2, p4 = lane & 3;
#pragma unroll 1
    for (int pass = 0; pass < 2; ++pass) {
        __syncthreads();
#pragma unroll
        for (int it = 0; it < 9; ++it) {
            const int item = tid + NTHR * it;
            if (item < SD_ROWS * 8) {
                const int row = item >> 3, ch = item & 7;
                int off;
                if (pass == 0) off = row - 512; else { const int t = row / 129, k = row - 129 * t; off = t - 16 * k; }
                v4u kq, vq;
                if (off < 0) {
                    const float* kp = ck + (size_t)(2048 + off) * 512 + 8 * ch; const float* vp = cv + (size_t)(2048 + off) * 512 + 8 * ch;
                    const f32x4 k0 = *(const GAS f32x4*)kp, k1 = *(const GAS f32x4*)(kp + 4), v0 = *(const GAS f32x4*)vp, v1 = *(const GAS f32x4*)(vp + 4);
                    kq.x = pk2(k0[0], k0[1]); kq.y = pk2(k0[2], k0[3]); kq.z = pk2(k1[0], k1[1]); kq.w = pk2(k1[2], k1[3]);
                    vq.x = pk2(v0[0], v0[1]); vq.y = pk2(v0[2], v0[3]); vq.z = pk2(v1[0], v1[1]); vq.w = pk2(v1[2], v1[3]);
                } else {
                    const bf16* rp = P5 + (size_t)(MP + 4 * b + off) * N5 + g * 64 + 8 * ch;
                    kq = *(const GAS v4u*)(rp + O_K); vq = *(const GAS v4u*)(rp + O_V);
                }
                *(LAS v4u*)(lds + SD_K + row * SD_KSTR + ch * 16) = kq;
                *(LAS v4u*)(lds + SD_V + (ch >> 2) * SD_VH + row * 64 + (ch & 3) * 16) = vq;
            }
        }
        __syncthreads();
        if (pass == 0 || wave < 4) {
            const int pat = pass == 0 ? (wave >> 2) : 2, t = wave & 3;
            auto rowof = [&](int k) -> int { k = k > 128 ? 128 : k; return pass == 0 ? (512 + t - (pat == 0 ? k : 4 * k)) : (129 * t + k); };
            bf16x8 qf[4];
            { const bf16* qp = P5 + (size_t)(MP + 4 * b + t) * N5 + pat * 2048 + (4 * g + (r & 3)) * 64 + 8 * h;
#pragma unroll
              for (int ks = 0; ks < 4; ++ks) qf[ks] = *(const GAS bf16x8*)(qp + 16 * ks); }
            f32x16 X[5];
#pragma unroll
            for (int kt = 0; kt < 5; ++kt) {
#pragma unroll
                for (int e = 0; e < 16; ++e) X[kt][e] = 0.f;
                const int krow = rowof(32 * kt + r);
#pragma unroll
                for (int ks = 0; ks < 4; ++ks) {
                    const bf16x8 kf = *(const LAS bf16x8*)(lds + SD_K + krow * SD_KSTR + (16 * ks + 8 * h) * 2);
                    X[kt] = MFMA32(kf, qf[ks], X[kt]);
                }
                __builtin_amdgcn_sched_barrier(0);
            }
            const float NEG = -3.0e38f;
            float mx = NEG;
#pragma unroll
            for (int kt = 0; kt < 5; ++kt)
#pragma unroll
                for (int e = 0; e < 16; ++e) { const bool ok = (32 * kt + crow(e, h)) <= 128; X[kt][e] = ok ? X[kt][e] : NEG; mx = fmaxf(mx, X[kt][e]); }
            mx = fmaxf(mx, __shfl_xor(mx, 32));
            const float msc = mx * 0.125f, c1 = 0.125f * 1.4426950408889634f, c2 = msc * 1.4426950408889634f;
            float den = 0.f;
#pragma unroll
            for (int kt = 0; kt < 5; ++kt)
#pragma unroll
                for (int e = 0; e < 16; ++e) { const float p = fexp2(X[kt][e] * c1 - c2); X[kt][e] = p; den += p; }
            den += __shfl_xor(den, 32);
            f32x16 Oa[2];
#pragma unroll
            for (int d = 0; d < 2; ++d)
#pragma unroll
                for (int e = 0; e < 16; ++e) Oa[d][e] = 0.f;
#pragma unroll
            for (int kt = 0; kt < 5; ++kt)
#pragma unroll
                for (int s2 = 0; s2 < 2; ++s2) {
                    const bf16x8 pf = pack8(X[kt][8 * s2], X[kt][8 * s2 + 1], X[kt][8 * s2 + 2], X[kt][8 * s2 + 3], X[kt][8 * s2 + 4], X[kt][8 * s2 + 5], X[kt][8 * s2 + 6], X[kt][8 * s2 + 7]);
                    const int k0 = 32 * kt + 16 * s2 + 4 * h + q4;
                    const int ra = rowof(k0), rb = rowof(k0 + 8);
#pragma unroll
                    for (int d = 0; d < 2; ++d) {
                        const LAS unsigned char* vb = lds + SD_V + d * SD_VH + 32 * g4 + 8 * p4;
                        const bf16x8 vf = cat8(trr(vb + ra * 64), trr(vb + rb * 64));
                        Oa[d] = MFMA32(vf, pf, Oa[d]);
                    }
                    __builtin_amdgcn_sched_barrier(0);
                }
            if (r < 4) {
                const float inv = 1.0f / den;
                LAS float* ob = Ob + ((pat * 4 + t) * 4 + r) * 64;
#pragma unroll
                for (int d = 0; d < 2; ++d)
#pragma unroll
                    for (int e = 0; e < 16; ++e) ob[32 * d + crow(e, h)] = Oa[d][e] * inv;
                if (h == 0) Lb[(pat * 4 + t) * 4 + r] = msc + __logf(den);
            }
        }
    }
    __syncthreads();
    bf16* MRG = (bf16*)(F.ws + WS_MRG);
    { const int i = tid * 2;
        const int d = i & 63, rep = (i >> 6) & 3, t = i >> 8;
        const float l0 = Lb[(0 * 4 + t) * 4 + rep], l1 = Lb[(1 * 4 + t) * 4 + rep], l2 = Lb[(2 * 4 + t) * 4 + rep];
        const float lm = fmaxf(l0, fmaxf(l1, l2)); float w0 = fexp(l0 - lm), w1 = fexp(l1 - lm), w2 = fexp(l2 - lm);
        const float inv = 1.0f / (w0 + w1 + w2); w0 *= inv; w1 *= inv; w2 *= inv;
        const LAS float* o0 = Ob + ((0 * 4 + t) * 4 + rep) * 64 + d; const LAS float* o1 = Ob + ((1 * 4 + t) * 4 + rep) * 64 + d; const LAS float* o2 = Ob + ((2 * 4 + t) * 4 + rep) * 64 + d;
        *(GAS unsigned*)(MRG + (size_t)(MP + 4 * b + t) * DM + (4 * g + rep) * 64 + d) = pk2(w0 * o0[0] + w1 * o1[0] + w2 * o2[0], w0 * o0[1] + w1 * o1[1] + w2 * o2[1]);
    }
}

DI void ssd_dt_scan(Frame& F, int t0, int head, float& dt0, float& dt1, float& acs0, float& acs1, float& total) {
    const float* DT = (const float*)(F.ws + WS_DT);
    const float bias = F.in[13][head], a = -__expf(F.in[14][head]);
    const int l = 2 * F.lane;
    dt0 = softplusf_(DT[(size_t)(t0 + l) * 32 + head] + bias); dt1 = softplusf_(DT[(size_t)(t0 + l + 1) * 32 + head] + bias);
    const float la0 = dt0 * a, la1 = dt1 * a;
    float s = la0 + la1;
#pragma unroll
    for (int o = 1; o < 64; o <<= 1) { const float v = __shfl_up(s, o); if (F.lane >= o) s += v; }
    acs1 = s; acs0 = s - la1; total = __shfl(s, 63);
}

template <class Sink>
DI void conv_task(Frame& F, int t0, int l0, int chabs, const Sink& sink) {
    const bf16* P1 = (const bf16*)(F.ws + WS_P1);
    const float* cw = F.in[11]; const float* cbias = F.in[12];
    float w[4][8], bs[8];
#pragma unroll
    for (int i = 0; i < 4; ++i) { const f32x4 a = *(const f32x4*)(cw + i * CONVD + chabs), b = *(const f32x4*)(cw + i * CONVD + chabs + 4);
        w[i][0] = a[0]; w[i][1] = a[1]; w[i][2] = a[2]; w[i][3] = a[3]; w[i][4] = b[0]; w[i][5] = b[1]; w[i][6] = b[2]; w[i][7] = b[3]; }
    { const f32x4 a = *(const f32x4*)(cbias + chabs), b = *(const f32x4*)(cbias + chabs + 4); bs[0] = a[0]; bs[1] = a[1]; bs[2] = a[2]; bs[3] = a[3]; bs[4] = b[0]; bs[5] = b[1]; bs[6] = b[2]; bs[7] = b[3]; }
    float hst[3][8];
#pragma unroll
    for (int i = 0; i < 3; ++i) {
        const int t = t0 + l0 - 3 + i; v4u u = (v4u){0u, 0u, 0u, 0u};
        if (t >= 0) u = *(const GAS v4u*)(P1 + (size_t)t * N1 + C_XBC + chabs);
        hst[i][0] = bflo(u.x); hst[i][1] = bfhi(u.x); hst[i][2] = bflo(u.y); hst[i][3] = bfhi(u.y); hst[i][4] = bflo(u.z); hst[i][5] = bfhi(u.z); hst[i][6] = bflo(u.w); hst[i][7] = bfhi(u.w);
    }
#pragma unroll
    for (int i = 0; i < 16; ++i) {
        const v4u u = *(const GAS v4u*)(P1 + (size_t)(t0 + l0 + i) * N1 + C_XBC + chabs);
        float cur[8] = {bflo(u.x), bfhi(u.x), bflo(u.y), bfhi(u.y), bflo(u.z), bfhi(u.z), bflo(u.w), bfhi(u.w)};
        float o[8];
#pragma unroll
        for (int j = 0; j < 8; ++j) { const float a = bs[j] + w[0][j] * hst[0][j] + w[1][j] * hst[1][j] + w[2][j] * hst[2][j] + w[3][j] * cur[j]; o[j] = siluf_(a);
            hst[0][j] = hst[1][j]; hst[1][j] = hst[2][j]; hst[2][j] = cur[j]; }
        sink(l0 + i, o);
    }
}

constexpr int SA_W = 0, SA_B = 8192, SA_BSTR = 320, SA_X = SA_B + 128 * SA_BSTR, SA_XSTR = 576;
DI void ssd_a_unit(Frame& F, int c, int g) {
    LAS unsigned char* lds = F.lds;
    LAS float* Wl = (LAS float*)(lds + SA_W);
    const int tid = F.tid, lane = F.lane, wave = F.wave, r = lane & 31, h = lane >> 5, t0 = 128 * c;
    bf16* XC = (bf16*)(F.ws + WS_XC); float* ST = (float*)(F.ws + WS_ST); float* CD = (float*)(F.ws + WS_CD);
    __syncthreads();
    { float dt0, dt1, a0, a1, tot; ssd_dt_scan(F, t0, 8 * g + wave, dt0, dt1, a0, a1, tot);
      Wl[wave * 128 + 2 * lane] = dt0 * __expf(tot - a0); Wl[wave * 128 + 2 * lane + 1] = dt1 * __expf(tot - a1);
      if (lane == 63) CD[c * 32 + 8 * g + wave] = __expf(tot); }
    __syncthreads();
    const int g4 = (lane >> 4) & 1, q4 = (lane & 15) >> 2, p4 = lane & 3;
#pragma unroll 1
    for (int half = 0; half < 2; ++half) {
        if (half == 0 || tid < 256) {
            int oct, run; if (half == 0) { oct = tid & 63; run = tid >> 6; } else { oct = 32 + (tid & 31); run = tid >> 5; }
            int chabs, kind, lcol, hh = 0;
            if (oct < 16) { kind = 0; chabs = 2048 + 128 * g + 8 * oct; lcol = 8 * oct; }
            else if (oct < 32) { kind = 1; chabs = 2560 + 128 * g + 8 * (oct - 16); lcol = 0; }
            else { kind = 2; const int idx = oct - 32, hl = idx >> 3; hh = 4 * half + hl; chabs = 512 * g + 64 * hh + 8 * (idx & 7); lcol = 64 * hl + 8 * (idx & 7); }
            conv_task(F, t0, 16 * run, chabs, [&](int l, const float (&o)[8]) {
                v4u pkd; pkd.x = pk2(o[0], o[1]); pkd.y = pk2(o[2], o[3]); pkd.z = pk2(o[4], o[5]); pkd.w = pk2(o[6], o[7]);
                *(GAS v4u*)(XC + (size_t)(t0 + l) * CONVD + chabs) = pkd;
                if (kind == 0) *(LAS v4u*)(lds + SA_B + l * SA_BSTR + lcol * 2) = pkd;
                else if (kind == 2) { const float wv = Wl[hh * 128 + l]; v4u s; s.x = pk2(o[0] * wv, o[1] * wv); s.y = pk2(o[2] * wv, o[3] * wv); s.z = pk2(o[4] * wv, o[5] * wv); s.w = pk2(o[6] * wv, o[7] * wv);
                    *(LAS v4u*)(lds + SA_X + l * SA_XSTR + lcol * 2) = s; }
            });
        }
        __syncthreads();
        { const int hl = wave >> 1, pt = wave & 1, head = 8 * g + 4 * half + hl;
          f32x16 acc[4];
#pragma unroll
          for (int nt = 0; nt < 4; ++nt)
#pragma unroll
              for (int e = 0; e < 16; ++e) acc[nt][e] = 0.f;
#pragma unroll
          for (int ks = 0; ks < 8; ++ks) {
              const int lrow = 16 * ks + 8 * h + q4;
              const LAS unsigned char* ap = lds + SA_X + lrow * SA_XSTR + (64 * hl + 32 * pt + 16 * g4 + 4 * p4) * 2;
              const bf16x8 af = cat8(trr(ap), trr(ap + 4 * SA_XSTR));
#pragma unroll
              for (int nt = 0; nt < 4; ++nt) {
                  const LAS unsigned char* bp = lds + SA_B + lrow * SA_BSTR + (32 * nt + 16 * g4 + 4 * p4) * 2;
                  const bf16x8 bfr = cat8(trr(bp), trr(bp + 4 * SA_BSTR));
                  acc[nt] = MFMA32(af, bfr, acc[nt]);
              }
          }
          float* sp = ST + ((size_t)(c * 32 + head) * 64) * 128;
#pragma unroll
          for (int nt = 0; nt < 4; ++nt)
#pragma unroll
              for (int e = 0; e < 16; ++e) sp[(size_t)(32 * pt + crow(e, h)) * 128 + 32 * nt + r] = acc[nt][e];
        }
        __syncthreads();
    }
}

DI void ssd_carry_phase(Frame& F) {
    const float* ST = (const float*)(F.ws + WS_ST); const float* CD = (const float*)(F.ws + WS_CD); bf16* HIN = (bf16*)(F.ws + WS_HIN);
    for (int gt = F.bid * NTHR + F.tid; gt < 131072; gt += F.G * NTHR) {
        const int e = 2 * gt, head = e >> 13;
        f32x2 hs = {0.f, 0.f};
#pragma unroll 1
        for (int c0 = 0; c0 < 64; c0 += 16) {
            f32x2 s[16]; float dc[16];
#pragma unroll
            for (int i = 0; i < 16; ++i) { s[i] = *(const GAS f32x2*)(ST + (size_t)(c0 + i) * 262144 + e); dc[i] = CD[(c0 + i) * 32 + head]; }
#pragma unroll
            for (int i = 0; i < 16; ++i) { *(GAS unsigned*)(HIN + (size_t)(c0 + i) * 262144 + e) = pk2(hs.x, hs.y); hs = hs * dc[i] + s[i]; }
        }
        *(GAS f32x2*)(F.out + OUT_PSSM + e) = hs;
    }
}

constexpr int SC_ACS = 0, SC_DT = 4096, SC_B = 8192, SC_STR = 272, SC_C = SC_B + 128 * SC_STR, SC_X = SC_C + 128 * SC_STR, SC_XSTR = 192, SC_H = SC_X + 128 * SC_XSTR, SC_SSQ = SC_H + 64 * SC_STR;
DI void ssd_c_unit(Frame& F, int c, int g) {
    LAS unsigned char* lds = F.lds;
    LAS float* ACS = (LAS float*)(lds + SC_ACS); LAS float* DTV = (LAS float*)(lds + SC_DT); LAS float* SSQ = (LAS float*)(lds + SC_SSQ);
    const int tid = F.tid, lane = F.lane, wave = F.wave, r = lane & 31, h = lane >> 5, t0 = 128 * c;
    const bf16* XC = (const bf16*)(F.ws + WS_XC); const bf16* HIN = (const bf16*)(F.ws + WS_HIN); const bf16* P1 = (const bf16*)(F.ws + WS_P1); bf16* MIX = (bf16*)(F.ws + WS_MIX);
    __syncthreads();
    { float dt0, dt1, a0, a1, tot; ssd_dt_scan(F, t0, 8 * g + wave, dt0, dt1, a0, a1, tot);
      ACS[wave * 128 + 2 * lane] = a0; ACS[wave * 128 + 2 * lane + 1] = a1; DTV[wave * 128 + 2 * lane] = dt0; DTV[wave * 128 + 2 * lane + 1] = dt1; }
#pragma unroll
    for (int i = 0; i < 4; ++i) { const int cc = tid + NTHR * i, row = cc >> 4, ch = cc & 15;
        *(LAS v4u*)(lds + SC_B + row * SC_STR + ch * 16) = *(const GAS v4u*)(XC + (size_t)(t0 + row) * CONVD + 2048 + 128 * g + 8 * ch);
        *(LAS v4u*)(lds + SC_C + row * SC_STR + ch * 16) = *(const GAS v4u*)(XC + (size_t)(t0 + row) * CONVD + 2560 + 128 * g + 8 * ch); }
    __syncthreads();
    const int lt = wave >> 1, pt = wave & 1, l = 32 * lt + r;
    const int g4 = (lane >> 4) & 1, q4 = (lane & 15) >> 2, p4 = lane & 3;
    const LAS unsigned char* cfp = lds + SC_C + l * SC_STR + 16 * h;
    unsigned Xp[4][8];
#pragma unroll
    for (int st = 0; st < 4; ++st) {
#pragma unroll
        for (int e = 0; e < 8; ++e) Xp[st][e] = 0u;
        if (st <= lt) {
            f32x16 X;
#pragma unroll
            for (int e = 0; e < 16; ++e) X[e] = 0.f;
#pragma unroll
            for (int ks = 0; ks < 8; ++ks) { const bf16x8 bfr = *(const LAS bf16x8*)(lds + SC_B + (32 * st + r) * SC_STR + (16 * ks + 8 * h) * 2); const bf16x8 cf = *(const LAS bf16x8*)(cfp + 32 * ks); X = MFMA32(bfr, cf, X); }
#pragma unroll
            for (int e = 0; e < 8; ++e) Xp[st][e] = pk2(X[2 * e], X[2 * e + 1]);
        }
    }
    float ssq = 0.f;
    bf16* myrow = MIX + (size_t)(t0 + l) * KMIX + 512 * g + 32 * pt + 4 * h;
#pragma unroll 1
    for (int hh = 0; hh < 8; ++hh) {
        const int head = 8 * g + hh;
        __syncthreads();
#pragma unroll
        for (int i = 0; i < 2; ++i) { const int cc = tid + NTHR * i;
            { const int row = cc >> 3, ch = cc & 7; *(LAS v4u*)(lds + SC_X + row * SC_XSTR + ch * 16) = *(const GAS v4u*)(XC + (size_t)(t0 + row) * CONVD + 512 * g + 64 * hh + 8 * ch); }
            { const int row = cc >> 4, ch = cc & 15; *(LAS v4u*)(lds + SC_H + row * SC_STR + ch * 16) = *(const GAS v4u*)(HIN + ((size_t)(c * 32 + head) * 64 + row) * 128 + 8 * ch); } }
        __syncthreads();
        f32x16 acc;
#pragma unroll
        for (int e = 0; e < 16; ++e) acc[e] = 0.f;
#pragma unroll
        for (int ks = 0; ks < 8; ++ks) { const bf16x8 hf = *(const LAS bf16x8*)(lds + SC_H + (32 * pt + r) * SC_STR + (16 * ks + 8 * h) * 2); const bf16x8 cf = *(const LAS bf16x8*)(cfp + 32 * ks); acc = MFMA32(hf, cf, acc); }
        const float al = ACS[hh * 128 + l], el = __expf(al);
#pragma unroll
        for (int e = 0; e < 16; ++e) acc[e] *= el;
#pragma unroll
        for (int st = 0; st < 4; ++st) {
            if (st <= lt) {
#pragma unroll
                for (int ss = 0; ss < 2; ++ss) {
                    float mv[8];
#pragma unroll
                    for (int j = 0; j < 8; ++j) {
                        const int e = 8 * ss + j, sl = crow(e, h), s = 32 * st + sl;
                        const float cb = (e & 1) ? bfhi(Xp[st][e >> 1]) : bflo(Xp[st][e >> 1]);
                        const float dec = __expf(al - ACS[hh * 128 + s]) * DTV[hh * 128 + s];
                        mv[j] = (st < lt || sl <= r) ? cb * dec : 0.f;
                    }
                    const bf16x8 mf = pack8(mv[0], mv[1], mv[2], mv[3], mv[4], mv[5], mv[6], mv[7]);
                    const LAS unsigned char* xp = lds + SC_X + (32 * st + 16 * ss + 4 * h + q4) * SC_XSTR + (32 * pt + 16 * g4 + 4 * p4) * 2;
                    const bf16x8 xf = cat8(trr(xp), trr(xp + 8 * SC_XSTR));
                    acc = MFMA32(xf, mf, acc);
                }
            }
        }
        const float dsk = F.in[15][head];
#pragma unroll
        for (int rq = 0; rq < 4; ++rq) {
            const int p0 = 32 * pt + 8 * rq + 4 * h;
            const v2u xx = *(const LAS v2u*)(lds + SC_X + l * SC_XSTR + p0 * 2);
            const v2u zz = *(const GAS v2u*)(P1 + (size_t)(t0 + l) * N1 + C_Z + 512 * g + 64 * hh + p0);
            const float xv[4] = {bflo(xx.x), bfhi(xx.x), bflo(xx.y), bfhi(xx.y)}, zv[4] = {bflo(zz.x), bfhi(zz.x), bflo(zz.y), bfhi(zz.y)};
            float y[4];
#pragma unroll
            for (int e = 0; e < 4; ++e) { y[e] = (acc[4 * rq + e] + dsk * xv[e]) * siluf_(zv[e]); ssq += y[e] * y[e]; }
            v2u w; w.x = pk2(y[0], y[1]); w.y = pk2(y[2], y[3]);
            *(GAS v2u*)(myrow + 64 * hh + 8 * rq) = w;
        }
    }
    ssq += __shfl_xor(ssq, 32);
    if (h == 0) SSQ[pt * 128 + l] = ssq;
    asm volatile("s_waitcnt vmcnt(0)" ::: "memory");
    __syncthreads();
    const float rstd = 1.0f / sqrtf((SSQ[l] + SSQ[128 + l]) * (1.f / 512.f) + EPS);
    const float* gn = F.in[16] + 512 * g + 32 * pt + 4 * h;
#pragma unroll 1
    for (int hh = 0; hh < 8; ++hh)
#pragma unroll
        for (int rq = 0; rq < 4; ++rq) {
            const f32x4 gg = *(const f32x4*)(gn + 64 * hh + 8 * rq);
            const v2u yy = __builtin_nontemporal_load((const GAS v2u*)(myrow + 64 * hh + 8 * rq));
            v2u w; w.x = pk2(bflo(yy.x) * rstd * gg[0], bfhi(yy.x) * rstd * gg[1]); w.y = pk2(bflo(yy.y) * rstd * gg[2], bfhi(yy.y) * rstd * gg[3]);
            *(GAS v2u*)(myrow + 64 * hh + 8 * rq) = w;
        }
}

DI void ssd_sample_unit(Frame& F, int b, int g) {
    LAS float* xc = (LAS float*)F.lds;
    LAS float* dtv = xc + 4 * 768;
    LAS float* dav = dtv + 32;
    LAS float* ys = dav + 32;
    LAS float* rs = ys + 4 * 512;
    const int tid = F.tid, lane = F.lane, wave = F.wave;
    const bf16* P1 = (const bf16*)(F.ws + WS_P1); const float* DT = (const float*)(F.ws + WS_DT); bf16* MIX = (bf16*)(F.ws + WS_MIX);
    const size_t row0 = (size_t)MP + 4 * b;
    __syncthreads();
    for (int ch = tid; ch < 768; ch += NTHR) {
        const int chabs = ch < 512 ? 512 * g + ch : (ch < 640 ? 2048 + 128 * g + (ch - 512) : 2560 + 128 * g + (ch - 640));
        float xp[7];
#pragma unroll
        for (int i = 0; i < 3; ++i) xp[i] = F.in[2][((size_t)b * 3 + i) * CONVD + chabs];
#pragma unroll
        for (int t = 0; t < 4; ++t) xp[3 + t] = bflo(P1[(row0 + t) * N1 + C_XBC + chabs]);
        const float w0 = F.in[11][chabs], w1 = F.in[11][CONVD + chabs], w2 = F.in[11][2 * CONVD + chabs], w3 = F.in[11][3 * CONVD + chabs], bb = F.in[12][chabs];
#pragma unroll
        for (int t = 0; t < 4; ++t) xc[t * 768 + ch] = siluf_(bb + w0 * xp[t] + w1 * xp[t + 1] + w2 * xp[t + 2] + w3 * xp[t + 3]);
    }
    if (tid < 32) { const int t = tid >> 3, hh = tid & 7, head = 8 * g + hh;
        const float dt = softplusf_(DT[(row0 + t) * 32 + head] + F.in[13][head]); dtv[tid] = dt; dav[tid] = __expf(dt * -__expf(F.in[14][head])); }
    __syncthreads();
    const int p = tid >> 3, ns = (tid & 7) * 16;
#pragma unroll 1
    for (int hh = 0; hh < 8; ++hh) {
        const int head = 8 * g + hh;
        const float* hp = F.in[3] + (((size_t)b * 32 + head) * 64 + p) * 128 + ns;
        float hv[16];
#pragma unroll
        for (int i = 0; i < 4; ++i) { const f32x4 v = *(const GAS f32x4*)(hp + 4 * i); hv[4 * i] = v[0]; hv[4 * i + 1] = v[1]; hv[4 * i + 2] = v[2]; hv[4 * i + 3] = v[3]; }
        const float dsk = F.in[15][head];
#pragma unroll
        for (int t = 0; t < 4; ++t) {
            const float da = dav[t * 8 + hh], xv = xc[t * 768 + 64 * hh + p], coef = dtv[t * 8 + hh] * xv;
            float part = 0.f;
#pragma unroll
            for (int i = 0; i < 16; ++i) { hv[i] = hv[i] * da + coef * xc[t * 768 + 512 + ns + i]; part += hv[i] * xc[t * 768 + 640 + ns + i]; }
            part += __shfl_xor(part, 1); part += __shfl_xor(part, 2); part += __shfl_xor(part, 4);
            if ((tid & 7) == 0) { const float z = bflo(P1[(row0 + t) * N1 + C_Z + 512 * g + 64 * hh + p]); ys[t * 512 + 64 * hh + p] = (part + dsk * xv) * siluf_(z); }
        }
        float* op = F.out + OUT_SSSM + (((size_t)b * 32 + head) * 64 + p) * 128 + ns;
#pragma unroll
        for (int i = 0; i < 4; ++i) *(GAS f32x4*)(op + 4 * i) = (f32x4){hv[4 * i], hv[4 * i + 1], hv[4 * i + 2], hv[4 * i + 3]};
    }
    __syncthreads();
    if (wave < 4) { float s = 0.f;
#pragma unroll
        for (int i = 0; i < 8; ++i) { const float v = ys[wave * 512 + lane + 64 * i]; s += v * v; }
        s = wave_sum(s); if (lane == 0) rs[wave] = 1.0f / sqrtf(s * (1.f / 512.f) + EPS); }
    __syncthreads();
    for (int i = tid; i < 4 * 256; i += NTHR) { const int t = i >> 8, cp = (i & 255) * 2; const float rr = rs[t];
        *(GAS unsigned*)(MIX + (row0 + t) * KMIX + 512 * g + cp) = pk2(ys[t * 512 + cp] * rr * F.in[16][512 * g + cp], ys[t * 512 + cp + 1] * rr * F.in[16][512 * g + cp + 1]); }
}

DI void merge_phase(Frame& F) {
    const bf16* O3 = (const bf16*)(F.ws + WS_O3); const float* LSE = (const float*)(F.ws + WS_LSE); bf16* MRG = (bf16*)(F.ws + WS_MRG);
    for (int i = F.bid * NTHR + F.tid; i < MP * 32 * 8; i += F.G * NTHR) {
        const int d8 = i & 7, hq = (i >> 3) & 31, t = i >> 8;
        const float l0 = LSE[(size_t)t * 32 + hq], l1 = LSE[(size_t)MROWS * 32 + (size_t)t * 32 + hq], l2 = LSE[(size_t)2 * MROWS * 32 + (size_t)t * 32 + hq];
        const float lm = fmaxf(l0, fmaxf(l1, l2)); float w0 = fexp(l0 - lm), w1 = fexp(l1 - lm), w2 = fexp(l2 - lm);
        const float inv = 1.0f / (w0 + w1 + w2); w0 *= inv; w1 *= inv; w2 *= inv;
        const size_t off = (size_t)t * DM + hq * 64 + d8 * 8;
        const v4u a = *(const GAS v4u*)(O3 + off), b = *(const GAS v4u*)(O3 + (size_t)MROWS * DM + off), c = *(const GAS v4u*)(O3 + (size_t)2 * MROWS * DM + off);
        v4u o;
        o.x = pk2(w0 * bflo(a.x) + w1 * bflo(b.x) + w2 * bflo(c.x), w0 * bfhi(a.x) + w1 * bfhi(b.x) + w2 * bfhi(c.x));
        o.y = pk2(w0 * bflo(a.y) + w1 * bflo(b.y) + w2 * bflo(c.y), w0 * bfhi(a.y) + w1 * bfhi(b.y) + w2 * bfhi(c.y));
        o.z = pk2(w0 * bflo(a.z) + w1 * bflo(b.z) + w2 * bflo(c.z), w0 * bfhi(a.z) + w1 * bfhi(b.z) + w2 * bfhi(c.z));
        o.w = pk2(w0 * bflo(a.w) + w1 * bflo(b.w) + w2 * bflo(c.w), w0 * bfhi(a.w) + w1 * bfhi(b.w) + w2 * bfhi(c.w));
        *(GAS v4u*)(MRG + off) = o;
    }
}

struct Args { const float* in[24]; float* out; unsigned char* ws; int ph_lo, ph_hi; };
__global__ void __launch_bounds__(NTHR, 2) mega_fwd(Args args) {
    extern __shared__ __attribute__((aligned(16))) unsigned char lds_raw[];
    Frame F;
    F.lds = (LAS unsigned char*)lds_raw;
    F.tid = threadIdx.x; F.lane = F.tid & 63; F.wave = __builtin_amdgcn_readfirstlane(F.tid >> 6);
    F.G = gridDim.x; F.bid = blockIdx.x;
    F.in = args.in;
    F.out = args.out; F.ws = args.ws;
    volatile LAS unsigned* MISC = (volatile LAS unsigned*)(F.lds + MISC_OFF);
    if (F.tid < 64) MISC[F.tid] = 0u;
    __syncthreads();
    gu32* ctl = (gu32*)(F.ws + WS_CTL);
#if MK_ONE_LAUNCH
    XcdBarrier bar = xcd_barrier_post((unsigned*)(ctl + CW_BAR), MISC + 8);
#define GRID_BAR() xcd_barrier(bar)
#else
#define GRID_BAR() do { } while (0)
#endif
    const int lo = args.ph_lo, hi = args.ph_hi;
#ifndef PH_MASK
#define PH_MASK 0x3ffff
#endif
#define IN(k) ((((PH_MASK) >> (k)) & 1) && lo <= (k) && (k) < hi)
#ifndef PROBE_DUP
#define PROBE_DUP -1
#endif
#define REPS(k) for (int rep_ = 0; rep_ < ((k) == PROBE_DUP ? 2 : 1); ++rep_)
#define SEAM(k) do { if (IN(k) && IN((k) + 1)) GRID_BAR(); } while (0)
    unsigned char* ws = F.ws;
    bf16* XN = (bf16*)(ws + WS_XN); bf16* P1 = (bf16*)(ws + WS_P1); bf16* MIX = (bf16*)(ws + WS_MIX); float* H = (float*)(ws + WS_H); bf16* U = (bf16*)(ws + WS_U);
    bf16* P5 = (bf16*)(ws + WS_P5); bf16* O3 = (bf16*)(ws + WS_O3); bf16* MRG = (bf16*)(ws + WS_MRG); float* LSE = (float*)(ws + WS_LSE);
    const float* rope = (const float*)(ws + WS_ROPE);
    using pg8::Gemm; using pg8::StaticOrder;

    if (IN(0)) REPS(0) { p0_prologue(F); } SEAM(0);
    if (IN(1)) REPS(1) { Gemm g{XN, (const bf16*)(ws + WS_W1T), MROWS, N1, DM}; StaticOrder S; S.init(MROWS, N1, F.G, F.bid, DM);
        pg8::EpiProj1 E{P1, (float*)(ws + WS_DT), rope, F.out};
        pg8::gemm_phase<pg8::EpiProj1, StaticOrder, true, true>(F.lds, g, S, E); } SEAM(1);
    if (IN(2)) REPS(2) {
        REPS(20) for (int u = F.bid; u < 256; u += F.G) ssd_a_unit(F, u >> 2, u & 3);
        REPS(21) for (int u = F.bid; u < 512; u += F.G) { const int qb = u >> 3, g = u & 7;
            attn_prompt_unit<true>(F, P1, N1, C_Q + g * 256, C_K + g * 64, C_V + g * 64, 1, 0, qb, 127, F.in[17] + 4 * g, MIX, KMIX, 2048 + g * 256, nullptr, 0); }
        REPS(22) for (int u = F.bid; u < 512; u += F.G) ssd_sample_unit(F, u >> 2, u & 3);
        REPS(23) for (int u = F.bid; u < 1024; u += F.G) attn_sample_swa_unit(F, u >> 3, u & 7);
    } SEAM(2);
    if (IN(3)) REPS(3) { ssd_carry_phase(F); } SEAM(3);
    if (IN(4)) REPS(4) { for (int u = F.bid; u < 256; u += F.G) ssd_c_unit(F, u >> 2, u & 3); } SEAM(4);
    if (IN(5)) REPS(5) { __syncthreads(); Gemm g{MIX, (const bf16*)(ws + WS_W2T), MROWS, DM, KMIX}; pg8::SplitOrder S; S.init(F.G, F.bid, KMIX);
        pg8::EpiRes E{F.in[0], H, (float*)(ws + WS_PART)};
        pg8::gemm_phase<pg8::EpiRes, pg8::SplitOrder, true, true>(F.lds, g, S, E); } SEAM(5);
    if (IN(6)) REPS(6) { norm_phase(F, H, H + (size_t)MP * DM, F.in[9], XN, true); } SEAM(6);
    if (IN(7)) REPS(7) { Gemm g{XN, (const bf16*)(ws + WS_WM1T), MROWS, FF, DM}; StaticOrder S; S.init(MROWS, FF, F.G, F.bid, DM);
        pg8::EpiSq E{U};
        pg8::gemm_phase<pg8::EpiSq, StaticOrder, true, true>(F.lds, g, S, E); } SEAM(7);
    if (IN(8)) REPS(8) { Gemm g{U, (const bf16*)(ws + WS_WM2T), MROWS, DM, FF}; pg8::SplitOrder S; S.init(F.G, F.bid, FF);
        pg8::EpiRes E{H, H, (float*)(ws + WS_PART)};
        pg8::gemm_phase<pg8::EpiRes, pg8::SplitOrder, true, true>(F.lds, g, S, E); } SEAM(8);
    if (IN(9)) REPS(9) { norm_phase(F, H, H + (size_t)MP * DM, F.in[8] + DM, XN, true); } SEAM(9);
    if (IN(10)) REPS(10) { Gemm g{XN, (const bf16*)(ws + WS_W5T), MROWS, N5, DM}; StaticOrder S; S.init(MROWS, N5, F.G, F.bid, DM);
        pg8::EpiProj5 E{P5, rope, F.out};
        pg8::gemm_phase<pg8::EpiProj5, StaticOrder, true, true>(F.lds, g, S, E); } SEAM(10);
    if (IN(11)) REPS(11) {
        REPS(110) for (int u = F.bid; u < 1536; u += F.G) { const int pat = u >> 9, v = u & 511, blk = v >> 3, g = v & 7;
            const int dil = pat == 0 ? 1 : (pat == 1 ? 4 : 16), nb = 64 / dil, rho = blk / nb, cb = blk % nb;
            attn_prompt_unit<false>(F, P5, N5, pat * 2048 + g * 256, O_K + g * 64, O_V + g * 64, dil, rho, cb, 128, nullptr, O3 + (size_t)pat * MROWS * DM, DM, g * 256, LSE + (size_t)pat * MROWS * 32, 4 * g); }
        REPS(111) for (int u = F.bid; u < 1024; u += F.G) attn_sample_dil_unit(F, u >> 3, u & 7);
    } SEAM(11);
    if (IN(12)) REPS(12) { merge_phase(F); } SEAM(12);
    if (IN(13)) REPS(13) { __syncthreads(); Gemm g{MRG, (const bf16*)(ws + WS_W6T), MROWS, DM, DM}; pg8::SplitOrder S; S.init(F.G, F.bid, DM);
        pg8::EpiRes E{H, H, (float*)(ws + WS_PART)};
        pg8::gemm_phase<pg8::EpiRes, pg8::SplitOrder, true, true>(F.lds, g, S, E); } SEAM(13);
    if (IN(14)) REPS(14) { norm_phase(F, H, H + (size_t)MP * DM, F.in[9] + DM, XN, true); } SEAM(14);
    if (IN(15)) REPS(15) { Gemm g{XN, (const bf16*)(ws + WS_WM1T) + (size_t)FF * DM, MROWS, FF, DM}; StaticOrder S; S.init(MROWS, FF, F.G, F.bid, DM);
        pg8::EpiSq E{U};
        pg8::gemm_phase<pg8::EpiSq, StaticOrder, true, true>(F.lds, g, S, E); } SEAM(15);
    if (IN(16)) REPS(16) { Gemm g{U, (const bf16*)(ws + WS_WM2T) + (size_t)FF * DM, MROWS, DM, FF}; pg8::SplitOrder S; S.init(F.G, F.bid, FF);
        pg8::EpiRes E{H, H, (float*)(ws + WS_PART)};
        pg8::gemm_phase<pg8::EpiRes, pg8::SplitOrder, true, true>(F.lds, g, S, E); } SEAM(16);
    if (IN(17)) REPS(17) { const int gw = F.bid * NWAVES + F.wave, NGW = F.G * NWAVES;
        norm_sample_rows<true>(F, H + (size_t)MP * DM, F.in[23], nullptr, F.out + OUT_YS);
        for (int m = gw; m < MP; m += NGW) rms_row_f32(H + (size_t)m * DM, F.in[23], F.out + (size_t)m * DM, F.lane); }
#undef IN
#undef SEAM
}

extern "C" void kernel_launch(void* const* d_in, const int* in_sizes, int n_in, void* d_out, int out_size, void* d_ws, size_t ws_size, hipStream_t stream) {
    static int grid = 0;
    if (grid == 0) {
        if (n_in != 24 || in_sizes[0] != MP * DM || (size_t)out_size != OUT_END || ws_size < WS_END) {
            fprintf(stderr, "kernel_launch: unexpected shapes: n_in %d in0 %d out %d (want %zu) ws %zu (want >= %zu)\n", n_in, n_in > 0 ? in_sizes[0] : -1, out_size, (size_t)OUT_END, ws_size, (size_t)WS_END); grid = -1; return; }
        int dev = 0, cus = 0, per_cu = 0;
        if (hipGetDevice(&dev) != hipSuccess || hipDeviceGetAttribute(&cus, hipDeviceAttributeMultiprocessorCount, dev) != hipSuccess) { fprintf(stderr, "kernel_launch: device query failed\n"); grid = -1; return; }
        if (hipFuncSetAttribute((const void*)mega_fwd, hipFuncAttributeMaxDynamicSharedMemorySize, LDS_BYTES) != hipSuccess) { fprintf(stderr, "kernel_launch: hipFuncSetAttribute failed\n"); grid = -1; return; }
        if (hipOccupancyMaxActiveBlocksPerMultiprocessor(&per_cu, (const void*)mega_fwd, NTHR, LDS_BYTES) != hipSuccess || per_cu < 1) { fprintf(stderr, "kernel_launch: occupancy query says %d blocks per CU\n", per_cu); }
        (void)hipGetLastError();
        grid = cus;
    }
    if (grid < 0) return;
    (void)hipMemsetAsync((char*)d_ws + WS_CTL, 0, CTL_ZERO_BYTES, stream);
    Args a{};
    for (int i = 0; i < 24; ++i) a.in[i] = (const float*)d_in[i];
    a.out = (float*)d_out; a.ws = (unsigned char*)d_ws;
#if MK_ONE_LAUNCH
    a.ph_lo = 0; a.ph_hi = NPH;
    hipLaunchKernelGGL(mega_fwd, dim3(grid), dim3(NTHR), LDS_BYTES, stream, a);
#else
    for (int p = 0; p < NPH; ++p) { a.ph_lo = p; a.ph_hi = p + 1; hipLaunchKernelGGL(mega_fwd, dim3(grid), dim3(NTHR), LDS_BYTES, stream, a); }
#endif
    const hipError_t le = hipPeekAtLastError();
    if (le != hipSuccess) fprintf(stderr, "kernel_launch: launch failed: %s\n", hipGetErrorName(le));
}
```

Measured before the change: 2.597 ms.

## Tile GEMM operands into 256x64 blocks and overlap weight conversion with GEMM tails

Switches GEMM A/B operands (normalized activations, squared-ReLU output, merge output, transposed weights) to a blocked 256x64 tile layout, so each staged load reads one contiguous 32KB block instead of strided rows. Weight transposition is split into segments; later segments are converted by idle workgroups during the tail of earlier GEMM phases instead of all in the prologue. Norm loops prefetch the next row and hoist the gamma loads. Several probe macros are added. This carries correctness risk, because every producer and consumer must agree on the new layout and the deferred conversions must finish before their weights are used.

```diff
diff --git a/kernel.hip b/kernel.hip
--- a/kernel.hip
+++ b/kernel.hip
@@ -38,6 +38,8 @@
 DI float siluf_(float x) { return x * sigmoidf_(x); }
 DI float softplusf_(float x) { return x > 20.f ? x : log1pf(__expf(x)); }
 
+DI size_t ablk(int r, int c, int K) { return ((size_t)(r >> 8) * (K >> 6) + (c >> 6)) * 16384 + (size_t)((r & 255) * 64 + (c & 63)); }
+
 namespace pg8 {
 #define PG8_LAS __attribute__((address_space(3)))
 typedef unsigned short bf16_t;
@@ -73,10 +75,11 @@
     unsigned voffA[2], voffB[2];
 #pragma unroll
     for (int i = 0; i < 2; ++i) { int R, C; stage_rc(tid * 16 + i * 8192, R, C); const int Rb = Epi::PERM ? ((R & ~31) + perm32(R & 31)) : R;
-        voffA[i] = (unsigned)(R * K + C) * 2u; voffB[i] = (unsigned)(Rb * K + C) * 2u; }
-    const size_t kstep = (size_t)(BK * 2);
-    const size_t hstep = (size_t)HALF * K * 2;
-    const size_t tstep = 2 * hstep;
+        voffA[i] = (unsigned)(R * BK + C) * 2u; voffB[i] = (unsigned)(Rb * BK + C) * 2u; }
+    const size_t kstep = (size_t)BM * BK * 2;
+    const size_t hstep = (size_t)HALF * BK * 2;
+    const size_t tstep = (size_t)(K / BK) * kstep;
+    const size_t kstepB = (size_t)BM * BK * 2, hstepB = (size_t)HALF * BK * 2, tstepB = (size_t)(K / BK) * kstepB;
     const unsigned ldsw = (unsigned)wid * 1024u;
     const int aoff = lds_byte(wr * 64 + fr, fq * 8), boff = lds_byte(wc * 32 + fr, fq * 8);
 #define PG8_SA(b, h) (((b) * 2 + (h)) * HTB)
@@ -103,39 +106,43 @@
 #pragma unroll
                 for (int n = 0; n < 2; ++n) acc[a][b][m][n] = (f32x4){0.f, 0.f, 0.f, 0.f};
     bf16x8 At[4][2], B0[2][2], B1[2][2];
-    const char* cA = (const char*)g.A + (size_t)cur.pm * tstep + (size_t)cur.k0 * 2; const char* cB = (const char*)g.Bt + (size_t)cur.pn * tstep + (size_t)cur.k0 * 2;
+    const char* cA = (const char*)g.A + (size_t)cur.pm * tstep + (size_t)(cur.k0 / BK) * kstep; const char* cB = (const char*)g.Bt + (size_t)cur.pn * tstepB + (size_t)(cur.k0 / BK) * kstepB;
+#define PG8_ROT(u) 0
+    int rot = PG8_ROT(cur);
     S.a_ready(cur);
+    { const size_t o0 = (size_t)rot; cA += o0 * kstep; cB += o0 * kstepB; }
     if constexpr (SP2) {
-        PG8_STAGE(PG8_SB(0, 0), cB, voffB); PG8_STAGE(PG8_SB(0, 1), cB + hstep, voffB); PG8_STAGE(PG8_SA(0, 0), cA, voffA); PG8_STAGE(PG8_SA(0, 1), cA + hstep, voffA);
+        PG8_STAGE(PG8_SB(0, 0), cB, voffB); PG8_STAGE(PG8_SB(0, 1), cB + hstepB, voffB); PG8_STAGE(PG8_SA(0, 0), cA, voffA); PG8_STAGE(PG8_SA(0, 1), cA + hstep, voffA);
         if (wr == 1) PG8_BAR;
         PG8_WAIT_V(2); PG8_BAR;
-        PG8_STAGE(PG8_SB(1, 0), cB + kstep, voffB); PG8_STAGE(PG8_SA(1, 0), cA + kstep, voffA); PG8_STAGE(PG8_SB(1, 1), cB + hstep + kstep, voffB);
+        PG8_STAGE(PG8_SB(1, 0), cB + kstepB, voffB); PG8_STAGE(PG8_SA(1, 0), cA + kstep, voffA); PG8_STAGE(PG8_SB(1, 1), cB + hstepB + kstepB, voffB);
         PG8_WAIT_V(6); PG8_BAR;
     } else {
-        PG8_STAGE(PG8_SB(0, 0), cB, voffB); PG8_STAGE(PG8_SA(0, 0), cA, voffA); PG8_STAGE(PG8_SB(0, 1), cB + hstep, voffB); PG8_STAGE(PG8_SA(0, 1), cA + hstep, voffA);
+        PG8_STAGE(PG8_SB(0, 0), cB, voffB); PG8_STAGE(PG8_SA(0, 0), cA, voffA); PG8_STAGE(PG8_SB(0, 1), cB + hstepB, voffB); PG8_STAGE(PG8_SA(0, 1), cA + hstep, voffA);
         if (wr == 1) PG8_BAR;
         PG8_WAIT_V(4); PG8_BAR;
-        PG8_STAGE(PG8_SB(1, 0), cB + kstep, voffB); PG8_STAGE(PG8_SA(1, 0), cA + kstep, voffA); PG8_STAGE(PG8_SB(1, 1), cB + hstep + kstep, voffB);
+        PG8_STAGE(PG8_SB(1, 0), cB + kstepB, voffB); PG8_STAGE(PG8_SA(1, 0), cA + kstep, voffA); PG8_STAGE(PG8_SB(1, 1), cB + hstepB + kstepB, voffB);
         PG8_WAIT_V(6); PG8_BAR;
     }
+    cA -= (size_t)rot * kstep; cB -= (size_t)rot * kstepB;
     for (;;) {
         const bool has_next = S.next(ui + 1, nxt);
-        const char* nA = has_next ? (const char*)g.A + (size_t)nxt.pm * tstep + (size_t)nxt.k0 * 2 : cA; const char* nB = has_next ? (const char*)g.Bt + (size_t)nxt.pn * tstep + (size_t)nxt.k0 * 2 : cB;
-        const int nt = cur.nt;
+        const char* nA = has_next ? (const char*)g.A + (size_t)nxt.pm * tstep + (size_t)(nxt.k0 / BK) * kstep : cA; const char* nB = has_next ? (const char*)g.Bt + (size_t)nxt.pn * tstepB + (size_t)(nxt.k0 / BK) * kstepB : cB;
+        const int nt = cur.nt, ntm = nt - 1; const int nrot = has_next ? PG8_ROT(nxt) : rot;
         for (int t = 0; t < nt; t += 2) {
             const bool last = (t == nt - 2);
-            const char* a1 = cA + (size_t)(t + 1) * kstep;
-            const char* a2 = last ? nA : cA + (size_t)(t + 2) * kstep; const char* b2 = last ? nB : cB + (size_t)(t + 2) * kstep;
-            const char* a3 = a2 + kstep; const char* b3 = b2 + kstep;
+            const char* a1 = cA + (size_t)((t + rot) & ntm) * kstep + kstep;
+            const char* a2 = last ? nA + (size_t)nrot * kstep : cA + (size_t)((t + 2 + rot) & ntm) * kstep; const char* b2 = last ? nB + (size_t)nrot * kstepB : cB + (size_t)((t + 2 + rot) & ntm) * kstepB;
+            const char* a3 = a2 + kstep; const char* b3 = b2 + kstepB;
             if (last && has_next) S.a_ready(nxt);
             if constexpr (SP2) {
             PG8_LDB(B0, 0, 0); PG8_LDB(B1, 0, 1); PG8_SCHED; PG8_LDA(At, 0, 0); PG8_STAGE(PG8_SA(1, 1), a1 + hstep, voffA);
             PG8_WAIT_V(8); PG8_WAIT_L(0); PG8_BAR; PG8_MMA(0, 0, At, B0); PG8_MMA(0, 1, At, B1); PG8_BAR; PG8_SCHED;
-            PG8_LDA(At, 0, 1); PG8_STAGE(PG8_SB(0, 0), b2, voffB); PG8_STAGE(PG8_SB(0, 1), b2 + hstep, voffB); PG8_STAGE(PG8_SA(0, 0), a2, voffA);
+            PG8_LDA(At, 0, 1); PG8_STAGE(PG8_SB(0, 0), b2, voffB); PG8_STAGE(PG8_SB(0, 1), b2 + hstepB, voffB); PG8_STAGE(PG8_SA(0, 0), a2, voffA);
             PG8_WAIT_V(8); PG8_WAIT_L(0); PG8_BAR; PG8_MMA(1, 0, At, B0); PG8_MMA(1, 1, At, B1); PG8_BAR; PG8_SCHED;
             PG8_LDB(B0, 1, 0); PG8_LDB(B1, 1, 1); PG8_SCHED; PG8_LDA(At, 1, 0); PG8_STAGE(PG8_SA(0, 1), a2 + hstep, voffA);
             PG8_WAIT_V(8); PG8_WAIT_L(0); PG8_BAR; PG8_MMA(0, 0, At, B0); PG8_MMA(0, 1, At, B1); PG8_BAR; PG8_SCHED;
-            PG8_LDA(At, 1, 1); PG8_STAGE(PG8_SB(1, 0), b3, voffB); PG8_STAGE(PG8_SB(1, 1), b3 + hstep, voffB); PG8_STAGE(PG8_SA(1, 0), a3, voffA);
+            PG8_LDA(At, 1, 1); PG8_STAGE(PG8_SB(1, 0), b3, voffB); PG8_STAGE(PG8_SB(1, 1), b3 + hstepB, voffB); PG8_STAGE(PG8_SA(1, 0), a3, voffA);
             PG8_WAIT_V(8); PG8_WAIT_L(0); PG8_BAR; PG8_MMA(1, 0, At, B0); PG8_MMA(1, 1, At, B1); PG8_BAR; PG8_SCHED;
             } else {
             PG8_LDB(B0, 0, 0); PG8_SCHED; PG8_LDA(At, 0, 0); PG8_STAGE(PG8_SA(1, 1), a1 + hstep, voffA);
@@ -144,7 +151,7 @@
             PG8_BAR; PG8_WAIT_L(0); PG8_MMA(0, 1, At, B1); PG8_BAR;
             PG8_LDA(At, 0, 1); PG8_STAGE(PG8_SA(0, 0), a2, voffA);
             PG8_BAR; PG8_WAIT_L(0); PG8_MMA(1, 0, At, B0); PG8_BAR; PG8_SCHED;
-            PG8_STAGE(PG8_SB(0, 1), b2 + hstep, voffB);
+            PG8_STAGE(PG8_SB(0, 1), b2 + hstepB, voffB);
             PG8_WAIT_V(6); PG8_BAR; PG8_MMA(1, 1, At, B1); PG8_BAR;
             PG8_LDB(B0, 1, 0); PG8_SCHED; PG8_LDA(At, 1, 0); PG8_STAGE(PG8_SA(0, 1), a2 + hstep, voffA);
             PG8_WAIT_L(8); PG8_BAR; PG8_WAIT_L(0); PG8_MMA(0, 0, At, B0); PG8_BAR; PG8_SCHED;
@@ -152,7 +159,7 @@
             PG8_BAR; PG8_WAIT_L(0); PG8_MMA(0, 1, At, B1); PG8_BAR;
             PG8_LDA(At, 1, 1); PG8_STAGE(PG8_SA(1, 0), a3, voffA);
             PG8_BAR; PG8_WAIT_L(0); PG8_MMA(1, 0, At, B0); PG8_BAR; PG8_SCHED;
-            PG8_STAGE(PG8_SB(1, 1), b3 + hstep, voffB);
+            PG8_STAGE(PG8_SB(1, 1), b3 + hstepB, voffB);
             PG8_WAIT_V(6); PG8_BAR; PG8_MMA(1, 1, At, B1); PG8_BAR;
             }
         }
@@ -167,7 +174,7 @@
                 for (int m = 0; m < 4; ++m)
 #pragma unroll
                     for (int n = 0; n < 2; ++n) acc[a][b][m][n] = (f32x4){0.f, 0.f, 0.f, 0.f};
-        cur = nxt; cA = nA; cB = nB; ++ui;
+        cur = nxt; cA = nA; cB = nB; rot = nrot; ++ui;
         if constexpr (ALIGN_EPI) { if (wr == 1) PG8_BAR; }
     }
     PG8_WAIT_V(0);
@@ -184,6 +191,7 @@
 #undef PG8_WAIT_L
 #undef PG8_BAR
 #undef PG8_SCHED
+#undef PG8_ROT
 }
 }
 
@@ -345,8 +353,11 @@
 };
 struct EpiProj5 {
     static constexpr bool PERM = true, AFTER_DRAIN = false;
-    bf16* P5; const float* rope; float* out;
+    bf16* P5; const float* rope; float* out; int skip;
     DI void operator()(const f32x4 (&acc)[2][2][4][2], const Unit& u, int wr, int wc, int fr, int fq) const {
+#ifdef PROBE_EPISKIP
+        if (skip) return;
+#endif
         const int pn = u.pn, row0 = u.pm * BM + wr * 64 + fr;
         const bool dorope = (pn < 26) && ((wc & 1) == 0);
 #pragma unroll
@@ -428,7 +439,7 @@
                     f32x4 v0 = acc[ai][bj][m][0], v1 = acc[ai][bj][m][1];
 #pragma unroll
                     for (int e = 0; e < 4; ++e) { const float a = fmaxf(v0[e], 0.f), b = fmaxf(v1[e], 0.f); v0[e] = a * a; v1[e] = b * b; }
-                    st_bf16x8(U + (size_t)r * FF + cb, v0, v1);
+                    st_bf16x8(U + ablk(r, cb, FF), v0, v1);
                 }
             }
     }
@@ -450,20 +461,19 @@
 #pragma unroll
     for (int j = 0; j < 4; ++j) { const int n = (lane >> 3) + 8 * j; const LAS float* s = scr + (8 * c) * 33 + n;
         v4u o; o.x = pk2(s[0 * 33], s[1 * 33]); o.y = pk2(s[2 * 33], s[3 * 33]); o.z = pk2(s[4 * 33], s[5 * 33]); o.w = pk2(s[6 * 33], s[7 * 33]);
-        *(GAS v4u*)(WT + (size_t)(drow0 + n) * K + k0 + 8 * c) = o; }
+        const int nr = drow0 + n; *(GAS v4u*)(WT + ((size_t)(nr >> 8) * (K >> 6) + (k0 >> 6)) * 16384 + (nr & 255) * 64 + 8 * c) = o; }
     LDS_WAIT(); asm volatile("" ::: "memory");
 }
 DI int remap_w1(int n) { return n < 5120 ? n : (n < 5152 ? n - 5120 + C_DT : n - 32); }
-DI void rms_row_bf16(const float* xrow, const float* g, bf16* orow, int lane) {
+DI void rms_row_bf16(const float* xrow, const float* g, bf16* XN, int m, int lane) {
     const GAS f32x4* xr = (const GAS f32x4*)xrow + lane;
     f32x4 v[8]; float s = 0.f;
 #pragma unroll
     for (int j = 0; j < 8; ++j) { v[j] = xr[64 * j]; s += (v[j].x * v[j].x + v[j].y * v[j].y) + (v[j].z * v[j].z + v[j].w * v[j].w); }
     const float rs = 1.0f / sqrtf(wave_sum(s) * (1.f / DM) + EPS);
     const GAS f32x4* gr = (const GAS f32x4*)g + lane;
-    GAS v2u* o8 = (GAS v2u*)orow + lane;
-#pragma unroll
-    for (int j = 0; j < 8; ++j) { const f32x4 gg = gr[64 * j]; v2u o; o.x = pk2(v[j].x * rs * gg.x, v[j].y * rs * gg.y); o.y = pk2(v[j].z * rs * gg.z, v[j].w * rs * gg.w); o8[64 * j] = o; }
+#pragma unroll
+    for (int j = 0; j < 8; ++j) { const f32x4 gg = gr[64 * j]; v2u o; o.x = pk2(v[j].x * rs * gg.x, v[j].y * rs * gg.y); o.y = pk2(v[j].z * rs * gg.z, v[j].w * rs * gg.w); *(GAS v2u*)(XN + ablk(m, 4 * lane + 256 * j, DM)) = o; }
 }
 DI void rms_row_f32(const float* xrow, const float* g, float* orow, int lane) {
     const GAS f32x4* xr = (const GAS f32x4*)xrow + lane;
@@ -497,33 +507,68 @@
         const f32x4 g0 = *(const f32x4*)(g + col), g1 = *(const f32x4*)(g + col + 256);
         if (F32OUT) { *(GAS f32x4*)(OUTS + (size_t)row * DM + col) = v0 * rs * g0; *(GAS f32x4*)(OUTS + (size_t)row * DM + col + 256) = v1 * rs * g1; }
         else { v2u a, b; a.x = pk2(v0.x * rs * g0.x, v0.y * rs * g0.y); a.y = pk2(v0.z * rs * g0.z, v0.w * rs * g0.w); b.x = pk2(v1.x * rs * g1.x, v1.y * rs * g1.y); b.y = pk2(v1.z * rs * g1.z, v1.w * rs * g1.w);
-            *(GAS v2u*)(XNS + (size_t)row * DM + col) = a; *(GAS v2u*)(XNS + (size_t)row * DM + col + 256) = b; }
-    }
+            *(GAS v2u*)(XNS + ablk(MP + row, col, DM)) = a; *(GAS v2u*)(XNS + ablk(MP + row, col + 256, DM)) = b; }
+    }
+}
+DI void rms_load_row(const float* xrow, f32x4 (&v)[8], int lane) {
+    const GAS f32x4* xr = (const GAS f32x4*)xrow + lane;
+#pragma unroll
+    for (int j = 0; j < 8; ++j) v[j] = xr[64 * j];
+}
+DI float rms_scale(const f32x4 (&v)[8]) {
+    float s = 0.f;
+#pragma unroll
+    for (int j = 0; j < 8; ++j) s += (v[j].x * v[j].x + v[j].y * v[j].y) + (v[j].z * v[j].z + v[j].w * v[j].w);
+    return 1.0f / sqrtf(wave_sum(s) * (1.f / DM) + EPS);
 }
 DI void norm_phase(Frame& F, const float* HP, float* HS, const float* g, bf16* XN, bool partials) {
-    const int gw = F.bid * NWAVES + F.wave, NGW = F.G * NWAVES;
-    if (partials) norm_sample_rows<false>(F, HS, g, XN + (size_t)MP * DM, nullptr);
+    const int gw = F.bid * NWAVES + F.wave, NGW = F.G * NWAVES, lane = F.lane;
+    if (partials) norm_sample_rows<false>(F, HS, g, XN, nullptr);
     const int mend = partials ? MP : MROWS;
-    for (int m = gw; m < mend; m += NGW) rms_row_bf16(m < MP ? HP + (size_t)m * DM : HS + (size_t)(m - MP) * DM, g, XN + (size_t)m * DM, F.lane);
+    f32x4 gg[8];
+    { const GAS f32x4* gr = (const GAS f32x4*)g + lane;
+#pragma unroll
+      for (int j = 0; j < 8; ++j) gg[j] = gr[64 * j]; }
+    f32x4 cur[8], nxt[8];
+    int m = gw;
+    if (m < mend) rms_load_row(m < MP ? HP + (size_t)m * DM : HS + (size_t)(m - MP) * DM, cur, lane);
+    for (; m < mend; m += NGW) {
+        const int mn = m + NGW;
+        if (mn < mend) rms_load_row(mn < MP ? HP + (size_t)mn * DM : HS + (size_t)(mn - MP) * DM, nxt, lane);
+        const float rs = rms_scale(cur);
+#pragma unroll
+        for (int j = 0; j < 8; ++j) { v2u o; o.x = pk2(cur[j].x * rs * gg[j].x, cur[j].y * rs * gg[j].y); o.y = pk2(cur[j].z * rs * gg[j].z, cur[j].w * rs * gg[j].w); *(GAS v2u*)(XN + ablk(m, 4 * lane + 256 * j, DM)) = o; }
+#pragma unroll
+        for (int j = 0; j < 8; ++j) cur[j] = nxt[j];
+    }
+}
+
+DI void convert_matrix(Frame& F, const float* W, int K, int N, bf16* WT, bool remap, int wrank, int nw) {
+    LAS float* scr = (LAS float*)(F.lds + F.wave * 16384);
+    const int nnb = N / 32, items = (K / 64) * nnb;
+    for (int it = wrank; it < items; it += nw) { const int kb = it / nnb, nb = it - kb * nnb; transpose_item(W, N, WT, K, 64 * kb, 32 * nb, remap ? remap_w1(32 * nb) : 32 * nb, scr, F.lane); }
+}
+DI void convert_segment(Frame& F, int seg, int wrank, int nw) {
+    unsigned char* ws = F.ws;
+    if (seg == 0) convert_matrix(F, F.in[10], 2048, 8224, (bf16*)(ws + WS_W1T), true, wrank, nw);
+    if (seg == 1) { convert_matrix(F, F.in[18], 4096, 2048, (bf16*)(ws + WS_W2T), false, wrank, nw);
+                    convert_matrix(F, F.in[21], 2048, 8192, (bf16*)(ws + WS_WM1T), false, wrank, nw); }
+    if (seg == 2) { convert_matrix(F, F.in[22], 8192, 2048, (bf16*)(ws + WS_WM2T), false, wrank, nw);
+                    convert_matrix(F, F.in[19], 2048, 7168, (bf16*)(ws + WS_W5T), false, wrank, nw); }
+    if (seg == 3) { convert_matrix(F, F.in[20], 2048, 2048, (bf16*)(ws + WS_W6T), false, wrank, nw);
+                    convert_matrix(F, F.in[21] + (size_t)2048 * 8192, 2048, 8192, (bf16*)(ws + WS_WM1T) + (size_t)8192 * 2048, false, wrank, nw); }
+    if (seg == 4) convert_matrix(F, F.in[22] + (size_t)8192 * 2048, 8192, 2048, (bf16*)(ws + WS_WM2T) + (size_t)2048 * 8192, false, wrank, nw);
+}
+DI void tail_convert(Frame& F, int nwg, int seg) {
+    const int rem = nwg % F.G, first = rem == 0 ? 0 : rem;
+    if (F.bid >= first) { convert_segment(F, seg, (F.bid - first) * NWAVES + F.wave, (F.G - first) * NWAVES); __syncthreads(); }
 }
 
 DI void p0_prologue(Frame& F) {
-    LAS float* scr = (LAS float*)(F.lds + F.wave * 16384);
-    const int gw = F.bid * NWAVES + F.wave, NGW = F.G * NWAVES, lane = F.lane;
     unsigned char* ws = F.ws;
-    constexpr int I0 = 32 * 257, I1 = 64 * 64, I2 = 32 * 256, I4 = 128 * 64, I6 = 32 * 224, I7 = 32 * 64;
-    constexpr int NITEMS = I0 + I1 + 2 * I2 + 2 * I4 + I6 + I7;
-    for (int it = gw; it < NITEMS; it += NGW) {
-        int r = it;
-        if (r < I0) { const int kb = r / 257, nb = r % 257; transpose_item(F.in[10], 8224, (bf16*)(ws + WS_W1T), 2048, 64 * kb, 32 * nb, remap_w1(32 * nb), scr, lane); continue; } r -= I0;
-        if (r < I1) { const int kb = r / 64, nb = r % 64; transpose_item(F.in[18], 2048, (bf16*)(ws + WS_W2T), 4096, 64 * kb, 32 * nb, 32 * nb, scr, lane); continue; } r -= I1;
-        if (r < 2 * I2) { const int l = r / I2, q = r % I2, kb = q / 256, nb = q % 256; transpose_item(F.in[21] + (size_t)l * 2048 * 8192, 8192, (bf16*)(ws + WS_WM1T) + (size_t)l * 8192 * 2048, 2048, 64 * kb, 32 * nb, 32 * nb, scr, lane); continue; } r -= 2 * I2;
-        if (r < 2 * I4) { const int l = r / I4, q = r % I4, kb = q / 64, nb = q % 64; transpose_item(F.in[22] + (size_t)l * 8192 * 2048, 2048, (bf16*)(ws + WS_WM2T) + (size_t)l * 2048 * 8192, 8192, 64 * kb, 32 * nb, 32 * nb, scr, lane); continue; } r -= 2 * I4;
-        if (r < I6) { const int kb = r / 224, nb = r % 224; transpose_item(F.in[19], 7168, (bf16*)(ws + WS_W5T), 2048, 64 * kb, 32 * nb, 32 * nb, scr, lane); continue; } r -= I6;
-        { const int kb = r / 64, nb = r % 64; transpose_item(F.in[20], 2048, (bf16*)(ws + WS_W6T), 2048, 64 * kb, 32 * nb, 32 * nb, scr, lane); }
-    }
-    { GAS v4u* z = (GAS v4u*)((bf16*)(ws + WS_W1T) + (size_t)8224 * 2048); const int n16 = 224 * 2048 * 2 / 16;
-      for (int i = F.bid * NTHR + F.tid; i < n16; i += F.G * NTHR) z[i] = (v4u){0u, 0u, 0u, 0u}; }
+    convert_segment(F, 0, F.bid * NWAVES + F.wave, F.G * NWAVES);
+    { unsigned char* tb = ws + WS_W1T + (size_t)32 * 32 * 32768;
+      for (int i = F.bid * NTHR + F.tid; i < 32 * 1792; i += F.G * NTHR) { const int kt = i / 1792, j = i - kt * 1792; *(GAS v4u*)(tb + (size_t)kt * 32768 + 32 * 128 + (size_t)j * 16) = (v4u){0u, 0u, 0u, 0u}; } }
     { float* rope = (float*)(ws + WS_ROPE);
       for (int i = F.bid * NTHR + F.tid; i < 8196 * 8; i += F.G * NTHR) {
           const int pos = i >> 3, k = i & 7;
@@ -540,7 +585,7 @@
 
 constexpr int AT_KSTR = 144;
 constexpr int AT_K = 0, AT_V = 256 * AT_KSTR;
-template <bool SINK>
+template <bool SINK, bool OBLK>
 DI void attn_prompt_unit(Frame& F, const bf16* QKV, int ld, int qcol0, int kcol, int vcol, int dil, int rho, int cb, int maxd,
                          const float* sink4, bf16* O, int ldo, int ocol0, float* lse, int hq0) {
     LAS unsigned char* lds = F.lds;
@@ -619,7 +664,7 @@
                 __builtin_amdgcn_sched_barrier(0);
             }
         const float inv = 1.0f / den;
-        bf16* op = O + tq * ldo + ocol0 + rep * 64;
+        bf16* op = OBLK ? O + ablk((int)tq, ocol0 + rep * 64, ldo) : O + tq * ldo + ocol0 + rep * 64;
 #pragma unroll
         for (int d = 0; d < 2; ++d)
 #pragma unroll
@@ -679,7 +724,7 @@
     float o0 = 0.f, o1 = 0.f;
     for (int j = 0; j < 132; ++j) { const float p = Ps[qr * 136 + j]; o0 += p * Vs[j * 64 + 2 * ln]; o1 += p * Vs[j * 64 + 2 * ln + 1]; }
     bf16* MIX = (bf16*)(F.ws + WS_MIX);
-    *(GAS unsigned*)(MIX + (size_t)(MP + 4 * b + t) * KMIX + 2048 + (4 * g + rep) * 64 + 2 * ln) = pk2(o0, o1);
+    *(GAS unsigned*)(MIX + ablk(MP + 4 * b + t, 2048 + (4 * g + rep) * 64 + 2 * ln, KMIX)) = pk2(o0, o1);
 }
 
 constexpr int SD_ROWS = 516, SD_KSTR = 144, SD_K = 0, SD_V = SD_ROWS * SD_KSTR, SD_VH = SD_ROWS * 64, SD_OB = SD_V + 2 * SD_VH, SD_LB = SD_OB + 3 * 16 * 64 * 4;
@@ -789,7 +834,7 @@
         const float lm = fmaxf(l0, fmaxf(l1, l2)); float w0 = fexp(l0 - lm), w1 = fexp(l1 - lm), w2 = fexp(l2 - lm);
         const float inv = 1.0f / (w0 + w1 + w2); w0 *= inv; w1 *= inv; w2 *= inv;
         const LAS float* o0 = Ob + ((0 * 4 + t) * 4 + rep) * 64 + d; const LAS float* o1 = Ob + ((1 * 4 + t) * 4 + rep) * 64 + d; const LAS float* o2 = Ob + ((2 * 4 + t) * 4 + rep) * 64 + d;
-        *(GAS unsigned*)(MRG + (size_t)(MP + 4 * b + t) * DM + (4 * g + rep) * 64 + d) = pk2(w0 * o0[0] + w1 * o1[0] + w2 * o2[0], w0 * o0[1] + w1 * o1[1] + w2 * o2[1]);
+        *(GAS unsigned*)(MRG + ablk(MP + 4 * b + t, (4 * g + rep) * 64 + d, DM)) = pk2(w0 * o0[0] + w1 * o1[0] + w2 * o2[0], w0 * o0[1] + w1 * o1[1] + w2 * o2[1]);
     }
 }
 
@@ -940,7 +985,7 @@
         }
     }
     float ssq = 0.f;
-    bf16* myrow = MIX + (size_t)(t0 + l) * KMIX + 512 * g + 32 * pt + 4 * h;
+    bf16* myrow = MIX + ablk(t0 + l, 512 * g, KMIX) + 32 * pt + 4 * h;
 #pragma unroll 1
     for (int hh = 0; hh < 8; ++hh) {
         const int head = 8 * g + hh;
@@ -989,7 +1034,7 @@
 #pragma unroll
             for (int e = 0; e < 4; ++e) { y[e] = (acc[4 * rq + e] + dsk * xv[e]) * siluf_(zv[e]); ssq += y[e] * y[e]; }
             v2u w; w.x = pk2(y[0], y[1]); w.y = pk2(y[2], y[3]);
-            *(GAS v2u*)(myrow + 64 * hh + 8 * rq) = w;
+            *(GAS v2u*)(myrow + (size_t)16384 * hh + 8 * rq) = w;
         }
     }
     ssq += __shfl_xor(ssq, 32);
@@ -1003,9 +1048,9 @@
 #pragma unroll
         for (int rq = 0; rq < 4; ++rq) {
             const f32x4 gg = *(const f32x4*)(gn + 64 * hh + 8 * rq);
-            const v2u yy = __builtin_nontemporal_load((const GAS v2u*)(myrow + 64 * hh + 8 * rq));
+            const v2u yy = __builtin_nontemporal_load((const GAS v2u*)(myrow + (size_t)16384 * hh + 8 * rq));
             v2u w; w.x = pk2(bflo(yy.x) * rstd * gg[0], bfhi(yy.x) * rstd * gg[1]); w.y = pk2(bflo(yy.y) * rstd * gg[2], bfhi(yy.y) * rstd * gg[3]);
-            *(GAS v2u*)(myrow + 64 * hh + 8 * rq) = w;
+            *(GAS v2u*)(myrow + (size_t)16384 * hh + 8 * rq) = w;
         }
 }
 
@@ -1034,13 +1079,20 @@
         const float dt = softplusf_(DT[(row0 + t) * 32 + head] + F.in[13][head]); dtv[tid] = dt; dav[tid] = __expf(dt * -__expf(F.in[14][head])); }
     __syncthreads();
     const int p = tid >> 3, ns = (tid & 7) * 16;
+    const float* hbase = F.in[3] + (((size_t)b * 32 + 8 * g) * 64 + p) * 128 + ns;
+    f32x4 hn[4];
+#pragma unroll
+    for (int i = 0; i < 4; ++i) hn[i] = *(const GAS f32x4*)(hbase + 4 * i);
 #pragma unroll 1
     for (int hh = 0; hh < 8; ++hh) {
         const int head = 8 * g + hh;
-        const float* hp = F.in[3] + (((size_t)b * 32 + head) * 64 + p) * 128 + ns;
         float hv[16];
 #pragma unroll
-        for (int i = 0; i < 4; ++i) { const f32x4 v = *(const GAS f32x4*)(hp + 4 * i); hv[4 * i] = v[0]; hv[4 * i + 1] = v[1]; hv[4 * i + 2] = v[2]; hv[4 * i + 3] = v[3]; }
+        for (int i = 0; i < 4; ++i) { hv[4 * i] = hn[i][0]; hv[4 * i + 1] = hn[i][1]; hv[4 * i + 2] = hn[i][2]; hv[4 * i + 3] = hn[i][3]; }
+        if (hh < 7) {
+#pragma unroll
+            for (int i = 0; i < 4; ++i) hn[i] = *(const GAS f32x4*)(hbase + (size_t)(hh + 1) * 8192 + 4 * i);
+        }
         const float dsk = F.in[15][head];
 #pragma unroll
         for (int t = 0; t < 4; ++t) {
@@ -1062,7 +1114,7 @@
         s = wave_sum(s); if (lane == 0) rs[wave] = 1.0f / sqrtf(s * (1.f / 512.f) + EPS); }
     __syncthreads();
     for (int i = tid; i < 4 * 256; i += NTHR) { const int t = i >> 8, cp = (i & 255) * 2; const float rr = rs[t];
-        *(GAS unsigned*)(MIX + (row0 + t) * KMIX + 512 * g + cp) = pk2(ys[t * 512 + cp] * rr * F.in[16][512 * g + cp], ys[t * 512 + cp + 1] * rr * F.in[16][512 * g + cp + 1]); }
+        *(GAS unsigned*)(MIX + ablk((int)row0 + t, 512 * g + cp, KMIX)) = pk2(ys[t * 512 + cp] * rr * F.in[16][512 * g + cp], ys[t * 512 + cp + 1] * rr * F.in[16][512 * g + cp + 1]); }
 }
 
 DI void merge_phase(Frame& F) {
@@ -1079,7 +1131,7 @@
         o.y = pk2(w0 * bflo(a.y) + w1 * bflo(b.y) + w2 * bflo(c.y), w0 * bfhi(a.y) + w1 * bfhi(b.y) + w2 * bfhi(c.y));
         o.z = pk2(w0 * bflo(a.z) + w1 * bflo(b.z) + w2 * bflo(c.z), w0 * bfhi(a.z) + w1 * bfhi(b.z) + w2 * bfhi(c.z));
         o.w = pk2(w0 * bflo(a.w) + w1 * bflo(b.w) + w2 * bflo(c.w), w0 * bfhi(a.w) + w1 * bfhi(b.w) + w2 * bfhi(c.w));
-        *(GAS v4u*)(MRG + off) = o;
+        *(GAS v4u*)(MRG + ablk(t, hq * 64 + d8 * 8, DM)) = o;
     }
 }
 
@@ -1107,11 +1159,18 @@
 #define PH_MASK 0x3ffff
 #endif
 #define IN(k) ((((PH_MASK) >> (k)) & 1) && lo <= (k) && (k) < hi)
+#ifndef PROBE_DUP2
+#define PROBE_DUP2 -1
+#endif
 #ifndef PROBE_DUP
 #define PROBE_DUP -1
 #endif
 #define REPS(k) for (int rep_ = 0; rep_ < ((k) == PROBE_DUP ? 2 : 1); ++rep_)
+#ifdef PROBE_DBLBAR
+#define SEAM(k) do { if (IN(k) && IN((k) + 1)) { GRID_BAR(); GRID_BAR(); } } while (0)
+#else
 #define SEAM(k) do { if (IN(k) && IN((k) + 1)) GRID_BAR(); } while (0)
+#endif
     unsigned char* ws = F.ws;
     bf16* XN = (bf16*)(ws + WS_XN); bf16* P1 = (bf16*)(ws + WS_P1); bf16* MIX = (bf16*)(ws + WS_MIX); float* H = (float*)(ws + WS_H); bf16* U = (bf16*)(ws + WS_U);
     bf16* P5 = (bf16*)(ws + WS_P5); bf16* O3 = (bf16*)(ws + WS_O3); bf16* MRG = (bf16*)(ws + WS_MRG); float* LSE = (float*)(ws + WS_LSE);
@@ -1121,11 +1180,14 @@
     if (IN(0)) REPS(0) { p0_prologue(F); } SEAM(0);
     if (IN(1)) REPS(1) { Gemm g{XN, (const bf16*)(ws + WS_W1T), MROWS, N1, DM}; StaticOrder S; S.init(MROWS, N1, F.G, F.bid, DM);
         pg8::EpiProj1 E{P1, (float*)(ws + WS_DT), rope, F.out};
-        pg8::gemm_phase<pg8::EpiProj1, StaticOrder, true, true>(F.lds, g, S, E); } SEAM(1);
+        pg8::gemm_phase<pg8::EpiProj1, StaticOrder, true, true>(F.lds, g, S, E); tail_convert(F, (MROWS / 256) * (N1 / 256), 1); }
+    if (IN(1) && PROBE_DUP2 == 1) { Gemm g{XN, (const bf16*)(ws + WS_W1T), MROWS, N1, DM}; StaticOrder S; S.init(MROWS, N1, F.G, F.bid, DM);
+        pg8::EpiProj1 E{P1, (float*)(ws + WS_DT), rope, F.out};
+        pg8::gemm_phase<pg8::EpiProj1, StaticOrder, true, true>(F.lds, g, S, E); tail_convert(F, (MROWS / 256) * (N1 / 256), 1); } SEAM(1);
     if (IN(2)) REPS(2) {
         REPS(20) for (int u = F.bid; u < 256; u += F.G) ssd_a_unit(F, u >> 2, u & 3);
         REPS(21) for (int u = F.bid; u < 512; u += F.G) { const int qb = u >> 3, g = u & 7;
-            attn_prompt_unit<true>(F, P1, N1, C_Q + g * 256, C_K + g * 64, C_V + g * 64, 1, 0, qb, 127, F.in[17] + 4 * g, MIX, KMIX, 2048 + g * 256, nullptr, 0); }
+            attn_prompt_unit<true, true>(F, P1, N1, C_Q + g * 256, C_K + g * 64, C_V + g * 64, 1, 0, qb, 127, F.in[17] + 4 * g, MIX, KMIX, 2048 + g * 256, nullptr, 0); }
         REPS(22) for (int u = F.bid; u < 512; u += F.G) ssd_sample_unit(F, u >> 2, u & 3);
         REPS(23) for (int u = F.bid; u < 1024; u += F.G) attn_sample_swa_unit(F, u >> 3, u & 7);
     } SEAM(2);
@@ -1134,37 +1196,55 @@
     if (IN(5)) REPS(5) { __syncthreads(); Gemm g{MIX, (const bf16*)(ws + WS_W2T), MROWS, DM, KMIX}; pg8::SplitOrder S; S.init(F.G, F.bid, KMIX);
         pg8::EpiRes E{F.in[0], H, (float*)(ws + WS_PART)};
         pg8::gemm_phase<pg8::EpiRes, pg8::SplitOrder, true, true>(F.lds, g, S, E); } SEAM(5);
-    if (IN(6)) REPS(6) { norm_phase(F, H, H + (size_t)MP * DM, F.in[9], XN, true); } SEAM(6);
+    if (IN(6)) REPS(6) { norm_phase(F, H, H + (size_t)MP * DM, F.in[9], XN, rep_ == 0); } SEAM(6);
     if (IN(7)) REPS(7) { Gemm g{XN, (const bf16*)(ws + WS_WM1T), MROWS, FF, DM}; StaticOrder S; S.init(MROWS, FF, F.G, F.bid, DM);
         pg8::EpiSq E{U};
-        pg8::gemm_phase<pg8::EpiSq, StaticOrder, true, true>(F.lds, g, S, E); } SEAM(7);
+        pg8::gemm_phase<pg8::EpiSq, StaticOrder, true, true>(F.lds, g, S, E); tail_convert(F, (MROWS / 256) * (FF / 256), 2); }
+    if (IN(7) && PROBE_DUP2 == 7) { Gemm g{XN, (const bf16*)(ws + WS_WM1T), MROWS, FF, DM}; StaticOrder S; S.init(MROWS, FF, F.G, F.bid, DM);
+        pg8::EpiSq E{U};
+        pg8::gemm_phase<pg8::EpiSq, StaticOrder, true, true>(F.lds, g, S, E); tail_convert(F, (MROWS / 256) * (FF / 256), 2); } SEAM(7);
     if (IN(8)) REPS(8) { Gemm g{U, (const bf16*)(ws + WS_WM2T), MROWS, DM, FF}; pg8::SplitOrder S; S.init(F.G, F.bid, FF);
-        pg8::EpiRes E{H, H, (float*)(ws + WS_PART)};
+        pg8::EpiRes E{H, rep_ ? (float*)(ws + WS_O3) : H, (float*)(ws + WS_PART)};
         pg8::gemm_phase<pg8::EpiRes, pg8::SplitOrder, true, true>(F.lds, g, S, E); } SEAM(8);
-    if (IN(9)) REPS(9) { norm_phase(F, H, H + (size_t)MP * DM, F.in[8] + DM, XN, true); } SEAM(9);
+    if (IN(9)) REPS(9) { norm_phase(F, H, H + (size_t)MP * DM, F.in[8] + DM, XN, rep_ == 0); } SEAM(9);
     if (IN(10)) REPS(10) { Gemm g{XN, (const bf16*)(ws + WS_W5T), MROWS, N5, DM}; StaticOrder S; S.init(MROWS, N5, F.G, F.bid, DM);
-        pg8::EpiProj5 E{P5, rope, F.out};
-        pg8::gemm_phase<pg8::EpiProj5, StaticOrder, true, true>(F.lds, g, S, E); } SEAM(10);
+        pg8::EpiProj5 E{P5, rope, F.out, rep_};
+        pg8::gemm_phase<pg8::EpiProj5, StaticOrder, true, true>(F.lds, g, S, E); tail_convert(F, (MROWS / 256) * (N5 / 256), 3); } SEAM(10);
     if (IN(11)) REPS(11) {
         REPS(110) for (int u = F.bid; u < 1536; u += F.G) { const int pat = u >> 9, v = u & 511, blk = v >> 3, g = v & 7;
             const int dil = pat == 0 ? 1 : (pat == 1 ? 4 : 16), nb = 64 / dil, rho = blk / nb, cb = blk % nb;
-            attn_prompt_unit<false>(F, P5, N5, pat * 2048 + g * 256, O_K + g * 64, O_V + g * 64, dil, rho, cb, 128, nullptr, O3 + (size_t)pat * MROWS * DM, DM, g * 256, LSE + (size_t)pat * MROWS * 32, 4 * g); }
+            attn_prompt_unit<false, false>(F, P5, N5, pat * 2048 + g * 256, O_K + g * 64, O_V + g * 64, dil, rho, cb, 128, nullptr, O3 + (size_t)pat * MROWS * DM, DM, g * 256, LSE + (size_t)pat * MROWS * 32, 4 * g); }
         REPS(111) for (int u = F.bid; u < 1024; u += F.G) attn_sample_dil_unit(F, u >> 3, u & 7);
     } SEAM(11);
     if (IN(12)) REPS(12) { merge_phase(F); } SEAM(12);
     if (IN(13)) REPS(13) { __syncthreads(); Gemm g{MRG, (const bf16*)(ws + WS_W6T), MROWS, DM, DM}; pg8::SplitOrder S; S.init(F.G, F.bid, DM);
-        pg8::EpiRes E{H, H, (float*)(ws + WS_PART)};
+        pg8::EpiRes E{H, rep_ ? (float*)(ws + WS_O3) : H, (float*)(ws + WS_PART)};
         pg8::gemm_phase<pg8::EpiRes, pg8::SplitOrder, true, true>(F.lds, g, S, E); } SEAM(13);
-    if (IN(14)) REPS(14) { norm_phase(F, H, H + (size_t)MP * DM, F.in[9] + DM, XN, true); } SEAM(14);
+    if (IN(14)) REPS(14) { norm_phase(F, H, H + (size_t)MP * DM, F.in[9] + DM, XN, rep_ == 0); } SEAM(14);
     if (IN(15)) REPS(15) { Gemm g{XN, (const bf16*)(ws + WS_WM1T) + (size_t)FF * DM, MROWS, FF, DM}; StaticOrder S; S.init(MROWS, FF, F.G, F.bid, DM);
         pg8::EpiSq E{U};
-        pg8::gemm_phase<pg8::EpiSq, StaticOrder, true, true>(F.lds, g, S, E); } SEAM(15);
+        pg8::gemm_phase<pg8::EpiSq, StaticOrder, true, true>(F.lds, g, S, E); tail_convert(F, (MROWS / 256) * (FF / 256), 4); } SEAM(15);
     if (IN(16)) REPS(16) { Gemm g{U, (const bf16*)(ws + WS_WM2T) + (size_t)FF * DM, MROWS, DM, FF}; pg8::SplitOrder S; S.init(F.G, F.bid, FF);
-        pg8::EpiRes E{H, H, (float*)(ws + WS_PART)};
+        pg8::EpiRes E{H, rep_ ? (float*)(ws + WS_O3) : H, (float*)(ws + WS_PART)};
         pg8::gemm_phase<pg8::EpiRes, pg8::SplitOrder, true, true>(F.lds, g, S, E); } SEAM(16);
     if (IN(17)) REPS(17) { const int gw = F.bid * NWAVES + F.wave, NGW = F.G * NWAVES;
         norm_sample_rows<true>(F, H + (size_t)MP * DM, F.in[23], nullptr, F.out + OUT_YS);
-        for (int m = gw; m < MP; m += NGW) rms_row_f32(H + (size_t)m * DM, F.in[23], F.out + (size_t)m * DM, F.lane); }
+        f32x4 gg[8];
+        { const GAS f32x4* gr = (const GAS f32x4*)F.in[23] + F.lane;
+#pragma unroll
+          for (int j = 0; j < 8; ++j) gg[j] = gr[64 * j]; }
+        f32x4 cur[8], nxt[8];
+        int m = gw;
+        if (m < MP) rms_load_row(H + (size_t)m * DM, cur, F.lane);
+        for (; m < MP; m += NGW) {
+            if (m + NGW < MP) rms_load_row(H + (size_t)(m + NGW) * DM, nxt, F.lane);
+            const float rs = rms_scale(cur);
+            GAS f32x4* o = (GAS f32x4*)(F.out + (size_t)m * DM) + F.lane;
+#pragma unroll
+            for (int j = 0; j < 8; ++j) o[64 * j] = cur[j] * rs * gg[j];
+#pragma unroll
+            for (int j = 0; j < 8; ++j) cur[j] = nxt[j];
+        } }
 #undef IN
 #undef SEAM
 }
@@ -1189,6 +1269,10 @@
 #if MK_ONE_LAUNCH
     a.ph_lo = 0; a.ph_hi = NPH;
     hipLaunchKernelGGL(mega_fwd, dim3(grid), dim3(NTHR), LDS_BYTES, stream, a);
+#ifdef PROBE_TWICE
+    (void)hipMemsetAsync((char*)d_ws + WS_CTL, 0, CTL_ZERO_BYTES, stream);
+    hipLaunchKernelGGL(mega_fwd, dim3(grid), dim3(NTHR), LDS_BYTES, stream, a);
+#endif
 #else
     for (int p = 0; p < NPH; ++p) { a.ph_lo = p; a.ph_hi = p + 1; hipLaunchKernelGGL(mega_fwd, dim3(grid), dim3(NTHR), LDS_BYTES, stream, a); }
 #endif
```

Result: faster. 2.496 ms, median of 2 (-3.9%).
